# Optimization experiments

Hardware: AMD Instinct MI355X
Metric: run time of the kernel (lower is better)

The kernel has to match this reference:

```python
"""Hybrid diffusion / flow-matching backbone: DEPTH post-norm (DeepNorm) layers over latent
tokens, with an un-noised context prefix that shares the trunk weights.

Inputs:
  x      (BATCH, SEQ, D_MODEL)       noisy latent tokens, flattened grid of width GRID_W
  c      (BATCH, D_MODEL)            per-sample conditioning vector (timestep + pooled condition)
  ctx    (BATCH, CTX_LEN, D_MODEL)   context tokens (plain sequence, no grid, no position)
  c_ctx  (D_MODEL,)                  learned constant modulation vector for context tokens
  per-layer weights stacked on a leading DEPTH axis
Output:
  (BATCH, SEQ, D_MODEL) latent stream after DEPTH layers.

Each layer: adaLN-modulated token-mixing sub-layer made of three parallel branches
(2-D neighbourhood attention with relative-position bias, grouped-query attention with
qk-RMSNorm and 2-D axial rotary, short gated depthwise convolution) fed by one combined input
projection, each branch projected to D_MODEL, merged by per-channel sigmoid gates, then one
output projection; followed by an adaLN-modulated squared-ReLU MLP. Every sub-layer applies
x <- LayerNorm(alpha * x + gate * f(modulate(x))).
"""
import jax
import jax.numpy as jnp
from jax import lax

D_MODEL = 2048
BATCH = 16
SEQ = 2048
DEPTH = 2

GRID_W = 64
CTX_LEN = 256
HEAD_DIM = 128
BRANCH_W = D_MODEL // 2
NA_HEADS = BRANCH_W // HEAD_DIM
GQA_HEADS = BRANCH_W // HEAD_DIM
GQA_KV_HEADS = GQA_HEADS // 4
KV_W = GQA_KV_HEADS * HEAD_DIM
CONV_K = 3
MLP_HIDDEN = 4 * D_MODEL
N_BRANCH = 3
WIN_R = 8
WIN_C = 16
Q_BLOCK = 128
ROPE_THETA = 10000.0
NORM_EPS = 1e-6
NEG_INF = -1e30
ATTN_SCALE = HEAD_DIM ** -0.5
DN_ALPHA = (2 * DEPTH) ** 0.25
DN_BETA = (8 * DEPTH) ** -0.25

QA0 = 0
QB0 = QA0 + BRANCH_W
KA0 = QB0 + BRANCH_W
VA0 = KA0 + BRANCH_W
KB0 = VA0 + BRANCH_W
VB0 = KB0 + KV_W
CB0 = VB0 + KV_W
CC0 = CB0 + BRANCH_W
CX0 = CC0 + BRANCH_W
G0 = CX0 + BRANCH_W
IN_W = G0 + N_BRANCH * D_MODEL


def layer_norm(x):
    xf = x.astype(jnp.float32)
    mu = jnp.mean(xf, axis=-1, keepdims=True)
    var = jnp.mean(jnp.square(xf - mu), axis=-1, keepdims=True)
    return ((xf - mu) * lax.rsqrt(var + NORM_EPS)).astype(x.dtype)


def modulate(x, shift, scale):
    return layer_norm(x) * (1.0 + scale) + shift


def rms_norm(x, gain):
    xf = x.astype(jnp.float32)
    y = xf * lax.rsqrt(jnp.mean(jnp.square(xf), axis=-1, keepdims=True) + NORM_EPS)
    return y.astype(x.dtype) * gain


def split_heads(z, n_heads):
    b, n, _ = z.shape
    return z.reshape(b, n, n_heads, HEAD_DIM).transpose(0, 2, 1, 3)


def merge_heads(o):
    b, h, n, d = o.shape
    return o.transpose(0, 2, 1, 3).reshape(b, n, h * d)


def axial_rope_angles(n_tokens):
    t = jnp.arange(n_tokens)
    row = (t // GRID_W).astype(jnp.float32)
    col = (t % GRID_W).astype(jnp.float32)
    axis_dim = HEAD_DIM // 2
    freqs = ROPE_THETA ** (-jnp.arange(0, axis_dim, 2, dtype=jnp.float32) / axis_dim)
    return row[:, None] * freqs, col[:, None] * freqs


def rotate(x, ang):
    half = x.shape[-1] // 2
    x1, x2 = x[..., :half], x[..., half:]
    cos = jnp.cos(ang).astype(x.dtype)
    sin = jnp.sin(ang).astype(x.dtype)
    return jnp.concatenate([x1 * cos - x2 * sin, x1 * sin + x2 * cos], axis=-1)


def apply_axial_rope(x, ang_row, ang_col):
    half = HEAD_DIM // 2
    return jnp.concatenate([rotate(x[..., :half], ang_row), rotate(x[..., half:], ang_col)], axis=-1)


def grouped_attention(q, k, v):
    b, hq, n, d = q.shape
    hkv = k.shape[1]
    qg = q.reshape(b, hkv, hq // hkv, n, d)
    s = jnp.einsum('bkgqd,bksd->bkgqs', qg, k).astype(jnp.float32) * ATTN_SCALE
    p = jax.nn.softmax(s, axis=-1).astype(v.dtype)
    return jnp.einsum('bkgqs,bksd->bkgqd', p, v).reshape(b, hq, n, d)


def blocked_latent_attention(q, k, v, k_ctx, v_ctx):
    b, hq, s_len, d = q.shape
    hkv = k.shape[1]
    g = hq // hkv
    nb = s_len // Q_BLOCK
    k_all = jnp.concatenate([k, k_ctx], axis=2)
    v_all = jnp.concatenate([v, v_ctx], axis=2)
    qb = q.reshape(b, hkv, g, nb, Q_BLOCK, d).transpose(3, 0, 1, 2, 4, 5)

    def one_block(q_blk):
        sc = jnp.einsum('bkgqd,bksd->bkgqs', q_blk, k_all).astype(jnp.float32) * ATTN_SCALE
        p = jax.nn.softmax(sc, axis=-1).astype(v_all.dtype)
        return jnp.einsum('bkgqs,bksd->bkgqd', p, v_all)

    o = lax.map(one_block, qb)
    return o.transpose(1, 2, 3, 0, 4, 5).reshape(b, hq, s_len, d)


def neighbourhood_attention(q, k, v, k_ctx, v_ctx, rpb):
    b, h, s_len, d = q.shape
    rows = s_len // GRID_W
    wr = min(WIN_R, rows)
    r = jnp.arange(rows)
    row_start = jnp.clip(r - wr // 2, 0, rows - wr)
    key_rows = row_start[:, None] + jnp.arange(wr)[None, :]
    col = jnp.arange(GRID_W)
    col_start = jnp.clip(col - WIN_C // 2, 0, GRID_W - WIN_C)
    in_win = (col[None, :] >= col_start[:, None]) & (col[None, :] < col_start[:, None] + WIN_C)
    dr_idx = key_rows - r[:, None] + WIN_R - 1
    dc_idx = jnp.clip(col[None, :] - col[:, None], -(WIN_C - 1), WIN_C - 1) + WIN_C - 1
    bias = rpb[:, dr_idx[:, None, :, None], dc_idx[None, :, None, :]].astype(jnp.float32)
    bias = jnp.where(in_win[None, None, :, None, :], bias, NEG_INF)
    qg = q.reshape(b, h, rows, GRID_W, d)
    kg = k.reshape(b, h, rows, GRID_W, d)[:, :, key_rows]
    vg = v.reshape(b, h, rows, GRID_W, d)[:, :, key_rows]
    s_loc = jnp.einsum('bhrqd,bhrwkd->bhrqwk', qg, kg).astype(jnp.float32) * ATTN_SCALE + bias[None]
    n_loc = wr * GRID_W
    s_loc = s_loc.reshape(b, h, rows, GRID_W, n_loc)
    s_ctx = jnp.einsum('bhrqd,bhld->bhrql', qg, k_ctx).astype(jnp.float32) * ATTN_SCALE
    p = jax.nn.softmax(jnp.concatenate([s_loc, s_ctx], axis=-1), axis=-1).astype(v.dtype)
    p_loc = p[..., :n_loc].reshape(b, h, rows, GRID_W, wr, GRID_W)
    o = (jnp.einsum('bhrqwk,bhrwkd->bhrqd', p_loc, vg)
         + jnp.einsum('bhrql,bhld->bhrqd', p[..., n_loc:], v_ctx))
    return o.reshape(b, h, s_len, d)


def short_conv(u, w):
    return lax.conv_general_dilated(
        u, w[:, None, :], window_strides=(1,), padding=[(CONV_K // 2, CONV_K // 2)],
        dimension_numbers=('NWC', 'WIO', 'NWC'), feature_group_count=u.shape[-1])


def conv_branch(z, conv_w):
    b_gate, c_gate, u = z[..., CB0:CC0], z[..., CC0:CX0], z[..., CX0:G0]
    return b_gate * short_conv(c_gate * u, conv_w)


def merge_branches(z, o_na, o_gqa, y_conv, w_branch, w_o):
    g = jax.nn.sigmoid(z[..., G0:].astype(jnp.float32)).astype(z.dtype)
    g_na, g_gqa, g_conv = jnp.split(g, N_BRANCH, axis=-1)
    m = (g_na * (merge_heads(o_na) @ w_branch[0])
         + g_gqa * (merge_heads(o_gqa) @ w_branch[1])
         + g_conv * (y_conv @ w_branch[2]))
    return m @ w_o


def squared_relu_mlp(h, w_up, w_down):
    return jnp.square(jax.nn.relu(h @ w_up)) @ w_down


def token_mixer(h, hc, w_in, w_branch, w_o, rpb, q_gain, k_gain, conv_w, ang_row, ang_col, with_ctx_out):
    z = h @ w_in
    if with_ctx_out:
        zc = hc @ w_in
        zc_kv = zc[..., KA0:CB0]
    else:
        zc_kv = hc @ w_in[:, KA0:CB0]
    ka_c = split_heads(zc_kv[..., :BRANCH_W], NA_HEADS)
    va_c = split_heads(zc_kv[..., BRANCH_W:2 * BRANCH_W], NA_HEADS)
    kb_c = rms_norm(split_heads(zc_kv[..., 2 * BRANCH_W:2 * BRANCH_W + KV_W], GQA_KV_HEADS), k_gain)
    vb_c = split_heads(zc_kv[..., 2 * BRANCH_W + KV_W:], GQA_KV_HEADS)
    o_na = neighbourhood_attention(
        split_heads(z[..., QA0:QB0], NA_HEADS), split_heads(z[..., KA0:VA0], NA_HEADS),
        split_heads(z[..., VA0:KB0], NA_HEADS), ka_c, va_c, rpb)
    qb = apply_axial_rope(rms_norm(split_heads(z[..., QB0:KA0], GQA_HEADS), q_gain), ang_row, ang_col)
    kb = apply_axial_rope(rms_norm(split_heads(z[..., KB0:VB0], GQA_KV_HEADS), k_gain), ang_row, ang_col)
    o_gqa = blocked_latent_attention(qb, kb, split_heads(z[..., VB0:CB0], GQA_KV_HEADS), kb_c, vb_c)
    out = merge_branches(z, o_na, o_gqa, conv_branch(z, conv_w), w_branch, w_o)
    if not with_ctx_out:
        return out, None
    o_na_c = grouped_attention(split_heads(zc[..., QA0:QB0], NA_HEADS), ka_c, va_c)
    qb_c = rms_norm(split_heads(zc[..., QB0:KA0], GQA_HEADS), q_gain)
    o_gqa_c = grouped_attention(qb_c, kb_c, vb_c)
    out_c = merge_branches(zc, o_na_c, o_gqa_c, conv_branch(zc, conv_w), w_branch, w_o)
    return out, out_c


def setup_inputs(seed: int = 0) -> dict:
    key = jax.random.key(seed)
    ks = jax.random.split(key, 17)

    def nrm(k, shape, s):
        return jax.random.normal(k, shape, jnp.float32) * s

    return {
        'x': nrm(ks[0], (BATCH, SEQ, D_MODEL), 1.0),
        'c': nrm(ks[1], (BATCH, D_MODEL), 1.0),
        'ctx': nrm(ks[2], (BATCH, CTX_LEN, D_MODEL), 1.0),
        'c_ctx': nrm(ks[3], (D_MODEL,), 1.0),
        'w_mod': nrm(ks[4], (DEPTH, D_MODEL, 6 * D_MODEL), 0.5 * D_MODEL ** -0.5),
        'b_mod': nrm(ks[5], (DEPTH, 6 * D_MODEL), 0.02),
        'w_in': nrm(ks[6], (DEPTH, D_MODEL, IN_W), D_MODEL ** -0.5),
        'rpb': nrm(ks[7], (DEPTH, NA_HEADS, 2 * WIN_R - 1, 2 * WIN_C - 1), 0.1),
        'q_gain': 1.0 + nrm(ks[8], (DEPTH, HEAD_DIM), 0.02),
        'k_gain': 1.0 + nrm(ks[9], (DEPTH, HEAD_DIM), 0.02),
        'conv_w': nrm(ks[10], (DEPTH, CONV_K, BRANCH_W), CONV_K ** -0.5),
        'w_branch': nrm(ks[11], (DEPTH, N_BRANCH, BRANCH_W, D_MODEL), DN_BETA * BRANCH_W ** -0.5),
        'w_o': nrm(ks[12], (DEPTH, D_MODEL, D_MODEL), DN_BETA * D_MODEL ** -0.5),
        'w_up': nrm(ks[13], (DEPTH, D_MODEL, MLP_HIDDEN), D_MODEL ** -0.5),
        'w_down': nrm(ks[14], (DEPTH, MLP_HIDDEN, D_MODEL), DN_BETA * MLP_HIDDEN ** -0.5),
        'ln_g': 1.0 + nrm(ks[15], (DEPTH, 2, D_MODEL), 0.02),
        'ln_b': nrm(ks[16], (DEPTH, 2, D_MODEL), 0.02),
    }


def reference(x, c, ctx, c_ctx, w_mod, b_mod, w_in, rpb, q_gain, k_gain, conv_w,
              w_branch, w_o, w_up, w_down, ln_g, ln_b):
    ang_row, ang_col = axial_rope_angles(x.shape[1])
    c_act = jax.nn.silu(c)
    cc_act = jax.nn.silu(c_ctx)
    for l in range(DEPTH):
        with_ctx_out = l < DEPTH - 1
        mod = jnp.split((c_act @ w_mod[l] + b_mod[l])[:, None, :], 6, axis=-1)
        mod_c = jnp.split(cc_act @ w_mod[l] + b_mod[l], 6, axis=-1)
        h = modulate(x, mod[0], mod[1])
        hc = modulate(ctx, mod_c[0], mod_c[1])
        mix, mix_c = token_mixer(h, hc, w_in[l], w_branch[l], w_o[l], rpb[l], q_gain[l], k_gain[l],
                                 conv_w[l], ang_row, ang_col, with_ctx_out)
        x = layer_norm(DN_ALPHA * x + mod[2] * mix) * ln_g[l, 0] + ln_b[l, 0]
        h = modulate(x, mod[3], mod[4])
        x = layer_norm(DN_ALPHA * x + mod[5] * squared_relu_mlp(h, w_up[l], w_down[l])) * ln_g[l, 1] + ln_b[l, 1]
        if with_ctx_out:
            ctx = layer_norm(DN_ALPHA * ctx + mod_c[2] * mix_c) * ln_g[l, 0] + ln_b[l, 0]
            hc = modulate(ctx, mod_c[3], mod_c[4])
            ctx = layer_norm(DN_ALPHA * ctx + mod_c[5] * squared_relu_mlp(hc, w_up[l], w_down[l])) * ln_g[l, 1] + ln_b[l, 1]
    return x
```

## Files before the change

### kernel.hip

```cpp
#include <hip/hip_runtime.h>
#include <cstdio>
#include <cstdint>
#include <cmath>

#define LAS __attribute__((address_space(3)))
#define GAS __attribute__((address_space(1)))
typedef unsigned short bf16_t;
typedef short bf16x8 __attribute__((ext_vector_type(8)));
typedef short s16x4 __attribute__((ext_vector_type(4)));
typedef float f32x4 __attribute__((ext_vector_type(4)));
typedef float f32x2 __attribute__((ext_vector_type(2)));
typedef float f32x16 __attribute__((ext_vector_type(16)));
typedef unsigned u32x4 __attribute__((ext_vector_type(4)));
typedef unsigned u32x2 __attribute__((ext_vector_type(2)));

#ifndef MK_PER_PHASE
#define MK_PER_PHASE 0
#endif

constexpr int DM = 2048, NB = 16, SEQ = 2048, CTXL = 256, HD = 128, HID = 8192, DEPTH = 2;
constexpr int QA0 = 0, QB0 = 1024, KA0 = 2048, VA0 = 3072, KB0 = 4096, VB0 = 4352, CB0 = 4608, CC0 = 5632, CX0 = 6656, G0 = 7680, INW = 13824;
constexpr int NLAT = NB * SEQ, NCTX = NB * CTXL, MALL = NLAT + NCTX;
constexpr int CHROWS = 16384, PAN_CH = 64, PAN_LAT = 128, PAN_CTX = 16;
constexpr float LN_EPS = 1e-6f, DN_ALPHA = 1.4142135623730951f, ATT_SCALE = 0.08838834764831845f;
constexpr int MODW = 6 * DM;

constexpr size_t MiB = 1u << 20;
constexpr size_t WS_CTL = 0, CTL_ZERO_BYTES = 1 * MiB;
constexpr size_t WS_MOD = 1 * MiB;
constexpr size_t WS_ROPE = 3 * MiB;
constexpr size_t WS_W = 4 * MiB;
constexpr size_t W_IN = 0, W_BR = 54 * MiB, W_O = 66 * MiB, W_UP = 74 * MiB, W_DN = 106 * MiB, W_LAYER = 138 * MiB;
constexpr size_t WS_CTXS = 280 * MiB;
constexpr size_t WS_H = 312 * MiB;
constexpr size_t WS_ZC = 456 * MiB;
constexpr size_t WS_Z = 564 * MiB;
constexpr size_t WS_END = 996 * MiB;
static_assert(WS_W + 2 * W_LAYER <= WS_CTXS && WS_H + (size_t)MALL * DM * 2 <= WS_ZC && WS_ZC + (size_t)NCTX * INW * 2 <= WS_Z && WS_Z + (size_t)CHROWS * INW * 2 <= WS_END, "ws map");
static_assert((size_t)(CHROWS + NCTX) * HID * 2 <= WS_END - WS_Z, "U overlay");
constexpr int CW_TMO = 0, CW_BAR = 4096;

constexpr int RING_BYTES = 131072;
constexpr int SCR_BYTES = 139264;
constexpr int LDSCTL_OFF = SCR_BYTES, MISC_OFF = LDSCTL_OFF + 64;
constexpr int LDS_BYTES = 147456;

#define RLX_AGENT __ATOMIC_RELAXED, __HIP_MEMORY_SCOPE_AGENT
#define LDS_WAIT() asm volatile("s_waitcnt lgkmcnt(0)" ::: "memory")
#define VM_WAIT() asm volatile("s_waitcnt vmcnt(0)" ::: "memory")
__device__ __forceinline__ unsigned cvt_pk_bf16(float lo, float hi) { unsigned r; asm volatile("v_cvt_pk_bf16_f32 %0, %1, %2" : "=v"(r) : "v"(lo), "v"(hi)); return r; }
__device__ __forceinline__ float bflo(unsigned w) { return __uint_as_float(w << 16); }
__device__ __forceinline__ float bfhi(unsigned w) { return __uint_as_float(w & 0xffff0000u); }
__device__ __forceinline__ int lane_id_opaque() { int l; asm volatile("v_mbcnt_lo_u32_b32 %0, -1, 0\n\tv_mbcnt_hi_u32_b32 %0, -1, %0" : "=v"(l)); return l; }
__device__ __forceinline__ float shfl_xor_l(float v, int mask, int lane) { return __uint_as_float((unsigned)__builtin_amdgcn_ds_bpermute((lane ^ mask) << 2, (int)__float_as_uint(v))); }
__device__ __forceinline__ float wave_sum(float v, int lane) {
#pragma unroll
    for (int o = 1; o < 64; o <<= 1) v += shfl_xor_l(v, o, lane);
    return v;
}

#define XB_TMO      128
#define XB_XCNT(j)  (256  + 64 * (j))
#define XB_XSUB(j)  (1280 + 64 * (j))
#define XB_XGEN(j)  (2304 + 64 * (j))
#define XB_TOP      3328
#define XB_TOPGEN   3392
#define XCD_BAR_WORDS 3456
#define XB_SPIN_CAP (1u << 20)
__device__ __forceinline__ unsigned xb_ld(unsigned* p)              { return __hip_atomic_load(p, __ATOMIC_RELAXED, __HIP_MEMORY_SCOPE_AGENT); }
__device__ __forceinline__ unsigned xb_add(unsigned* p, unsigned v) { return __hip_atomic_fetch_add(p, v, __ATOMIC_RELAXED, __HIP_MEMORY_SCOPE_AGENT); }
__device__ __forceinline__ unsigned xb_xcc_id() { return (unsigned)__builtin_amdgcn_s_getreg((3 << 11) | 20) & 0xFu; }
#define XB_SPIN(cond, bar) do { unsigned _sp = 0; while (cond) { __builtin_amdgcn_s_sleep(1); \
    if ((++_sp & 255u) == 0u) { if (xb_ld(&(bar)[XB_TMO])) break; if (_sp > XB_SPIN_CAP) { atomicAdd(&(bar)[XB_TMO], 1u); break; } } } } while (0)
struct XcdBarrier { unsigned* bar; unsigned x; volatile LAS unsigned* st; };
__device__ __forceinline__ XcdBarrier xcd_barrier_post(unsigned* bar, volatile LAS unsigned* st) {
    XcdBarrier b; b.bar = bar; b.x = xb_xcc_id(); b.st = st;
    if (threadIdx.x == 0) (void)xb_add(&bar[XB_XCNT(b.x)], 1u);
    return b;
}
__device__ __forceinline__ void xcd_barrier_complete(unsigned* bar, unsigned x, unsigned& nloc, unsigned& nx) {
    const unsigned G = gridDim.x * gridDim.y * gridDim.z;
    unsigned sum, cnt, mine, sp = 0u;
    for (;;) {
        sum = 0u; cnt = 0u; mine = 0u;
#pragma unroll
        for (unsigned j = 0; j < 16; ++j) { const unsigned c = xb_ld(&bar[XB_XCNT(j)]); sum += c; cnt += (c > 0u) ? 1u : 0u; mine = (j == x) ? c : mine; }
        if (sum == G) break;
        __builtin_amdgcn_s_sleep(1);
        if ((++sp & 255u) == 0u) { if (xb_ld(&bar[XB_TMO])) break; if (sp > XB_SPIN_CAP) { atomicAdd(&bar[XB_TMO], 1u); break; } }
    }
    nloc = mine > 0u ? mine : 1u; nx = cnt > 0u ? cnt : 1u;
}
__device__ __forceinline__ void xcd_barrier(const XcdBarrier& b, const bool leader) {
    asm volatile("s_waitcnt vmcnt(0)" ::: "memory");
    __syncthreads();
    if (leader) {
        unsigned* bar = b.bar;
        __builtin_amdgcn_s_waitcnt(0);
        unsigned nloc = b.st[0], nx = b.st[1];
        if (nloc == 0u) { xcd_barrier_complete(bar, b.x, nloc, nx); b.st[0] = nloc; b.st[1] = nx; }
        const unsigned old = xb_add(&bar[XB_XSUB(b.x)], 1u);
        const unsigned gen = old / nloc;
        if (old + 1u == (gen + 1u) * nloc) {
            __builtin_amdgcn_fence(__ATOMIC_RELEASE, "agent");
            asm volatile("s_waitcnt vmcnt(0)" ::: "memory");
            const unsigned og = xb_add(&bar[XB_TOP], 1u);
            const unsigned tg = og / nx;
            if (og + 1u == (tg + 1u) * nx) xb_add(&bar[XB_TOPGEN], 1u);
            else XB_SPIN(xb_ld(&bar[XB_TOPGEN]) == tg, bar);
            __builtin_amdgcn_fence(__ATOMIC_ACQUIRE, "agent");
            xb_add(&bar[XB_XGEN(b.x)], 1u);
            asm volatile("s_waitcnt vmcnt(0)" ::: "memory");
        } else {
            XB_SPIN(xb_ld(&bar[XB_XGEN(b.x)]) == gen, bar);
            __builtin_amdgcn_fence(__ATOMIC_ACQUIRE, "agent");
            asm volatile("s_waitcnt vmcnt(0)" ::: "memory");
        }
    }
    __syncthreads();
}

namespace pg8 {
constexpr int BM = 256, BK = 64, HALF = 128, HTB = HALF * BK * 2, STAGE_BYTES = 8 * HTB;
__host__ __device__ __forceinline__ int lds_byte(int r, int c) { const int st = (r >> 4) * 2 + (c >> 5), rr = r & 15, cc = c & 31, ob = rr * 64 + cc * 2; return st * 1024 + (ob ^ (((ob >> 9) & 1) << 5)); }
__host__ __device__ __forceinline__ void stage_rc(int b, int& R, int& C) { const int st = b / 1024, sb = b % 1024, swz = sb ^ (((sb >> 9) & 1) << 5); R = (st >> 1) * 16 + swz / 64; C = (st & 1) * 32 + (swz % 64) / 2; }
__host__ __device__ __forceinline__ int perm32(int rho) { const int n = rho >> 4, i = rho & 15; return 8 * (i >> 2) + 4 * n + (i & 3); }
struct Unit { int pm, pn, seg; };
__device__ __forceinline__ void tile_map(int L, int nwg, int nM, int nN, int& pm, int& pn) {
    const int q = nwg / 8, r = nwg % 8, xcd = L % 8, off = L / 8;
    const int wgid = (xcd < r ? xcd * (q + 1) : r * (q + 1) + (xcd - r) * q) + off;
    const int nig = 8 * nN, gid = wgid / nig, fm = gid * 8, gsz = (nM - fm) < 8 ? (nM - fm) : 8;
    pm = fm + ((wgid % nig) % gsz); pn = (wgid % nig) / gsz;
}

template <class P>
__device__ __forceinline__ void gemm_phase(LAS unsigned char* lds, const P& p, const int tid) {
    const int wid = __builtin_amdgcn_readfirstlane(tid >> 6), lane = tid & 63, wr = wid >> 2, wc = wid & 3, fr = lane & 15, fq = lane >> 4;
    constexpr int nt = P::NT;
    unsigned voffA[2], voffB[2];
#pragma unroll
    for (int i = 0; i < 2; ++i) { int R, C; stage_rc(tid * 16 + i * 8192, R, C); const int Rb = P::PERM ? ((R & ~31) + perm32(R & 31)) : R;
        voffA[i] = (unsigned)(R * p.lda + C) * 2u; voffB[i] = (unsigned)(Rb * p.ldb + C) * 2u; }
    const size_t kstep = (size_t)(BK * 2);
    const size_t hstepA = (size_t)HALF * p.lda * 2, hstepB = (size_t)HALF * p.ldb * 2;
    const unsigned ldsw = (unsigned)wid * 1024u;
    const int aoff = lds_byte(wr * 64 + fr, fq * 8), boff = lds_byte(wc * 32 + fr, fq * 8);
#define PG8_SA(b, h) (((b) * 2 + (h)) * HTB)
#define PG8_SB(b, h) ((4 + (b) * 2 + (h)) * HTB)
#define PG8_STAGE(bufoff, gbase, voff) do { _Pragma("unroll") for (int _i = 0; _i < 2; ++_i) \
        __builtin_amdgcn_global_load_lds((const unsigned*)((const char*)(gbase) + (voff)[_i]), (LAS unsigned*)(lds + (bufoff) + ldsw + _i * 8192), 16, 0, 0); } while (0)
#define PG8_LDA(dst, b, h) do { _Pragma("unroll") for (int m = 0; m < 4; ++m) _Pragma("unroll") for (int k = 0; k < 2; ++k) dst[m][k] = *(const LAS bf16x8*)(lds + PG8_SA(b, h) + aoff + m * 2048 + k * 1024); } while (0)
#define PG8_LDB(dst, b, h) do { _Pragma("unroll") for (int n = 0; n < 2; ++n) _Pragma("unroll") for (int k = 0; k < 2; ++k) dst[n][k] = *(const LAS bf16x8*)(lds + PG8_SB(b, h) + boff + n * 2048 + k * 1024); } while (0)
#define PG8_MMA(ai, bj, At, Bt) do { __builtin_amdgcn_s_setprio(1); _Pragma("unroll") for (int m = 0; m < 4; ++m) _Pragma("unroll") for (int n = 0; n < 2; ++n) _Pragma("unroll") for (int k = 0; k < 2; ++k) \
        acc[ai][bj][m][n] = __builtin_amdgcn_mfma_f32_16x16x32_bf16(Bt[n][k], At[m][k], acc[ai][bj][m][n], 0, 0, 0); __builtin_amdgcn_s_setprio(0); } while (0)
#define PG8_WAIT_V(n) asm volatile("s_waitcnt vmcnt(" #n ")" ::: "memory")
#define PG8_WAIT_L(n) asm volatile("s_waitcnt lgkmcnt(" #n ")" ::: "memory")
#define PG8_BAR __builtin_amdgcn_s_barrier()
#define PG8_SCHED __builtin_amdgcn_sched_barrier(0)
    Unit cur, nxt; int ui = 0;
    if (!p.next(0, cur)) return;
    f32x4 acc[2][2][4][2];
#pragma unroll
    for (int a = 0; a < 2; ++a)
#pragma unroll
        for (int b = 0; b < 2; ++b)
#pragma unroll
            for (int m = 0; m < 4; ++m)
#pragma unroll
                for (int n = 0; n < 2; ++n) acc[a][b][m][n] = (f32x4){0.f, 0.f, 0.f, 0.f};
    bf16x8 At[4][2], B0[2][2], B1[2][2];
    const char* cA = p.a_ptr(cur); const char* cB = p.b_ptr(cur);
    PG8_STAGE(PG8_SB(0, 0), cB, voffB); PG8_STAGE(PG8_SB(0, 1), cB + hstepB, voffB); PG8_STAGE(PG8_SA(0, 0), cA, voffA); PG8_STAGE(PG8_SA(0, 1), cA + hstepA, voffA);
    if (wr == 1) PG8_BAR;
    PG8_WAIT_V(2); PG8_BAR;
    PG8_STAGE(PG8_SB(1, 0), cB + kstep, voffB); PG8_STAGE(PG8_SA(1, 0), cA + kstep, voffA); PG8_STAGE(PG8_SB(1, 1), cB + hstepB + kstep, voffB);
    PG8_WAIT_V(6); PG8_BAR;
    for (;;) {
        const bool has_next = p.next(ui + 1, nxt);
        const char* nA = has_next ? p.a_ptr(nxt) : cA; const char* nB = has_next ? p.b_ptr(nxt) : cB;
        for (int t = 0; t < nt; t += 2) {
            const bool last = (t == nt - 2);
            const char* a1 = cA + (size_t)(t + 1) * kstep;
            const char* a2 = last ? nA : cA + (size_t)(t + 2) * kstep; const char* b2 = last ? nB : cB + (size_t)(t + 2) * kstep;
            const char* a3 = a2 + kstep; const char* b3 = b2 + kstep;
            PG8_LDB(B0, 0, 0); PG8_LDB(B1, 0, 1); PG8_SCHED; PG8_LDA(At, 0, 0); PG8_STAGE(PG8_SA(1, 1), a1 + hstepA, voffA);
            PG8_WAIT_V(8); PG8_WAIT_L(0); PG8_BAR; PG8_MMA(0, 0, At, B0); PG8_MMA(0, 1, At, B1); PG8_BAR; PG8_SCHED;
            PG8_LDA(At, 0, 1); PG8_STAGE(PG8_SB(0, 0), b2, voffB); PG8_STAGE(PG8_SB(0, 1), b2 + hstepB, voffB); PG8_STAGE(PG8_SA(0, 0), a2, voffA);
            PG8_WAIT_V(8); PG8_WAIT_L(0); PG8_BAR; PG8_MMA(1, 0, At, B0); PG8_MMA(1, 1, At, B1); PG8_BAR; PG8_SCHED;
            PG8_LDB(B0, 1, 0); PG8_LDB(B1, 1, 1); PG8_SCHED; PG8_LDA(At, 1, 0); PG8_STAGE(PG8_SA(0, 1), a2 + hstepA, voffA);
            PG8_WAIT_V(8); PG8_WAIT_L(0); PG8_BAR; PG8_MMA(0, 0, At, B0); PG8_MMA(0, 1, At, B1); PG8_BAR; PG8_SCHED;
            PG8_LDA(At, 1, 1); PG8_STAGE(PG8_SB(1, 0), b3, voffB); PG8_STAGE(PG8_SB(1, 1), b3 + hstepB, voffB); PG8_STAGE(PG8_SA(1, 0), a3, voffA);
            PG8_WAIT_V(8); PG8_WAIT_L(0); PG8_BAR; PG8_MMA(1, 0, At, B0); PG8_MMA(1, 1, At, B1); PG8_BAR; PG8_SCHED;
        }
        if (wr == 0) PG8_BAR;
        p.epi(acc, cur, wr, wc, fr, fq);
        if (!has_next) break;
        if (!p.keep(cur)) {
#pragma unroll
            for (int a = 0; a < 2; ++a)
#pragma unroll
                for (int b = 0; b < 2; ++b)
#pragma unroll
                    for (int m = 0; m < 4; ++m)
#pragma unroll
                        for (int n = 0; n < 2; ++n) acc[a][b][m][n] = (f32x4){0.f, 0.f, 0.f, 0.f};
        }
        cur = nxt; cA = nA; cB = nB; ++ui;
        if (wr == 1) PG8_BAR;
    }
    PG8_WAIT_V(0);
    PG8_BAR;
#undef PG8_SA
#undef PG8_SB
#undef PG8_STAGE
#undef PG8_LDA
#undef PG8_LDB
#undef PG8_MMA
#undef PG8_WAIT_V
#undef PG8_WAIT_L
#undef PG8_BAR
#undef PG8_SCHED
}
}
using pg8::Unit;

struct TwoPart {
    int lat0, nNa, nMb, nNb, pn0b, G, c;
    __device__ __forceinline__ bool map(int L, Unit& u) const {
        const int nA = PAN_CH * nNa, nB = nMb * nNb; int pm, pn;
        if (L < nA) { pg8::tile_map(L, nA, PAN_CH, nNa, pm, pn); u.pm = lat0 + pm; u.pn = pn; return true; }
        if (L < nA + nB) { pg8::tile_map(L - nA, nB, nMb, nNb, pm, pn); u.pm = PAN_LAT + pm; u.pn = pn0b + pn; return true; }
        return false;
    }
};
__device__ __forceinline__ float sigmoid_c(float x) { x = fminf(fmaxf(x, -30.f), 30.f); return __builtin_amdgcn_rcpf(1.f + __builtin_amdgcn_exp2f(-1.4426950408889634f * x)); }

struct GInProj {
    static constexpr int NT = DM / 64; static constexpr bool PERM = true;
    const bf16_t* H; const bf16_t* W; bf16_t* Z; bf16_t* ZC; TwoPart tp; int lda, ldb;
    __device__ __forceinline__ bool next(int i, Unit& u) const { u.seg = 0; return tp.map(i * tp.G + tp.c, u); }
    __device__ __forceinline__ const char* a_ptr(const Unit& u) const { return (const char*)(H + (size_t)u.pm * 256 * DM); }
    __device__ __forceinline__ const char* b_ptr(const Unit& u) const { return (const char*)(W + (size_t)u.pn * 256 * DM); }
    __device__ __forceinline__ bool keep(const Unit&) const { return false; }
    __device__ __forceinline__ void epi(const f32x4 (&acc)[2][2][4][2], const Unit& u, int wr, int wc, int fr, int fq) const {
        bf16_t* base = (u.pm < PAN_LAT) ? Z + (size_t)(u.pm - tp.lat0) * 256 * INW : ZC + (size_t)(u.pm - PAN_LAT) * 256 * INW;
        const int row0 = wr * 64 + fr, col0 = u.pn * 256 + wc * 32 + 8 * fq; const bool gate = u.pn >= G0 / 256;
#pragma unroll
        for (int ai = 0; ai < 2; ++ai)
#pragma unroll
            for (int m = 0; m < 4; ++m) { bf16_t* rowp = base + (size_t)(row0 + ai * 128 + m * 16) * INW + col0;
#pragma unroll
                for (int bj = 0; bj < 2; ++bj) { f32x4 v0 = acc[ai][bj][m][0], v1 = acc[ai][bj][m][1];
                    if (gate) { v0 = (f32x4){sigmoid_c(v0[0]), sigmoid_c(v0[1]), sigmoid_c(v0[2]), sigmoid_c(v0[3])}; v1 = (f32x4){sigmoid_c(v1[0]), sigmoid_c(v1[1]), sigmoid_c(v1[2]), sigmoid_c(v1[3])}; }
                    u32x4 w; w.x = cvt_pk_bf16(v0[0], v0[1]); w.y = cvt_pk_bf16(v0[2], v0[3]); w.z = cvt_pk_bf16(v1[0], v1[1]); w.w = cvt_pk_bf16(v1[2], v1[3]);
                    *(u32x4*)(rowp + bj * 128) = w; } }
    }
};

struct GBranch {
    static constexpr int NT = 1024 / 64; static constexpr bool PERM = true;
    const bf16_t* Z; const bf16_t* ZC; const bf16_t* W; bf16_t* Hout; TwoPart tp; int lda, ldb;
    __device__ __forceinline__ bool next(int i, Unit& u) const { const int t = i / 3; u.seg = i - 3 * t; return tp.map(t * tp.G + tp.c, u); }
    __device__ __forceinline__ const bf16_t* zrow(const Unit& u) const { return (u.pm < PAN_LAT) ? Z + (size_t)(u.pm - tp.lat0) * 256 * INW : ZC + (size_t)(u.pm - PAN_LAT) * 256 * INW; }
    __device__ __forceinline__ const char* a_ptr(const Unit& u) const { return (const char*)(zrow(u) + (u.seg == 0 ? QA0 : (u.seg == 1 ? QB0 : CB0))); }
    __device__ __forceinline__ const char* b_ptr(const Unit& u) const { return (const char*)(W + (size_t)u.pn * 256 * 3072 + u.seg * 1024); }
    __device__ __forceinline__ bool keep(const Unit& u) const { return u.seg < 2; }
    __device__ __forceinline__ void epi(f32x4 (&acc)[2][2][4][2], const Unit& u, int wr, int wc, int fr, int fq) const {
        const bf16_t* zb = zrow(u) + G0; const int row0 = wr * 64 + fr, col0 = u.pn * 256 + wc * 32 + 8 * fq;
        const int seg = u.seg;
#pragma unroll
        for (int ai = 0; ai < 2; ++ai)
#pragma unroll
            for (int m = 0; m < 4; ++m) { const bf16_t* zr = zb + (size_t)(row0 + ai * 128 + m * 16) * INW + col0;
                if (seg < 2) {
#pragma unroll
                    for (int bj = 0; bj < 2; ++bj) { const u32x4 gp = *(const u32x4*)(zr + seg * 2048 + bj * 128), gn = *(const u32x4*)(zr + (seg + 1) * 2048 + bj * 128);
                        f32x4 r0, r1;
                        r0[0] = bflo(gp.x) * __builtin_amdgcn_rcpf(bflo(gn.x)); r0[1] = bfhi(gp.x) * __builtin_amdgcn_rcpf(bfhi(gn.x));
                        r0[2] = bflo(gp.y) * __builtin_amdgcn_rcpf(bflo(gn.y)); r0[3] = bfhi(gp.y) * __builtin_amdgcn_rcpf(bfhi(gn.y));
                        r1[0] = bflo(gp.z) * __builtin_amdgcn_rcpf(bflo(gn.z)); r1[1] = bfhi(gp.z) * __builtin_amdgcn_rcpf(bfhi(gn.z));
                        r1[2] = bflo(gp.w) * __builtin_amdgcn_rcpf(bflo(gn.w)); r1[3] = bfhi(gp.w) * __builtin_amdgcn_rcpf(bfhi(gn.w));
                        acc[ai][bj][m][0] *= r0; acc[ai][bj][m][1] *= r1; }
                } else {
                    bf16_t* orow = Hout + (size_t)(u.pm * 256 + row0 + ai * 128 + m * 16) * DM + col0;
#pragma unroll
                    for (int bj = 0; bj < 2; ++bj) { const u32x4 g = *(const u32x4*)(zr + 2 * 2048 + bj * 128);
                        const f32x4 v0 = acc[ai][bj][m][0] * (f32x4){bflo(g.x), bfhi(g.x), bflo(g.y), bfhi(g.y)}, v1 = acc[ai][bj][m][1] * (f32x4){bflo(g.z), bfhi(g.z), bflo(g.w), bfhi(g.w)};
                        u32x4 w; w.x = cvt_pk_bf16(v0[0], v0[1]); w.y = cvt_pk_bf16(v0[2], v0[3]); w.z = cvt_pk_bf16(v1[0], v1[1]); w.w = cvt_pk_bf16(v1[2], v1[3]);
                        *(u32x4*)(orow + bj * 128) = w; }
                }
                asm volatile("" ::: "memory"); }
    }
};

__device__ __forceinline__ void epi_residual(const f32x4 (&acc)[2][2][4][2], const float* res, float* out, const float* modv, int pn, int wr, int wc, int fr, int fq) {
    const int row0 = wr * 64 + fr, col0 = pn * 256 + wc * 32 + 4 * fq;
    f32x4 gv[2][2];
#pragma unroll
    for (int bj = 0; bj < 2; ++bj)
#pragma unroll
        for (int n = 0; n < 2; ++n) gv[bj][n] = *(const f32x4*)(modv + col0 + bj * 128 + n * 16);
#pragma unroll
    for (int ai = 0; ai < 2; ++ai)
#pragma unroll
        for (int m = 0; m < 4; ++m) { const size_t off = (size_t)(row0 + ai * 128 + m * 16) * DM + col0;
#pragma unroll
            for (int bj = 0; bj < 2; ++bj)
#pragma unroll
                for (int n = 0; n < 2; ++n) { const f32x4 r = *(const f32x4*)(res + off + bj * 128 + n * 16);
                    *(f32x4*)(out + off + bj * 128 + n * 16) = r * DN_ALPHA + gv[bj][n] * acc[ai][bj][m][n]; }
            asm volatile("" ::: "memory"); }
}
struct GRes {
    static constexpr bool PERM = false;
    const bf16_t* A_lat; const bf16_t* A_ctx;
    int a_lat0; const bf16_t* W; const float* res_lat; const float* res_ctx; float* out_lat; float* out_ctx; const float* mod; int modj; TwoPart tp; int lda, ldb;
    __device__ __forceinline__ bool nextu(int i, Unit& u) const { u.seg = 0; return tp.map(i * tp.G + tp.c, u); }
    __device__ __forceinline__ const char* a_ptr(const Unit& u) const { return (const char*)((u.pm < PAN_LAT) ? A_lat + (size_t)(u.pm - a_lat0) * 256 * lda : A_ctx + (size_t)(u.pm - PAN_LAT) * 256 * lda); }
    __device__ __forceinline__ const char* b_ptr(const Unit& u) const { return (const char*)(W + (size_t)u.pn * 256 * ldb); }
    __device__ __forceinline__ bool keep(const Unit&) const { return false; }
    __device__ __forceinline__ void epi(const f32x4 (&acc)[2][2][4][2], const Unit& u, int wr, int wc, int fr, int fq) const {
        if (u.pm < PAN_LAT) epi_residual(acc, res_lat + (size_t)u.pm * 256 * DM, out_lat + (size_t)u.pm * 256 * DM, mod + (size_t)(u.pm >> 3) * MODW + modj * DM, u.pn, wr, wc, fr, fq);
        else epi_residual(acc, res_ctx + (size_t)(u.pm - PAN_LAT) * 256 * DM, out_ctx + (size_t)(u.pm - PAN_LAT) * 256 * DM, mod + (size_t)16 * MODW + modj * DM, u.pn, wr, wc, fr, fq);
    }
};
struct GWo : GRes { static constexpr int NT = DM / 64; __device__ __forceinline__ bool next(int i, Unit& u) const { return nextu(i, u); } };
struct GDown : GRes { static constexpr int NT = HID / 64; __device__ __forceinline__ bool next(int i, Unit& u) const { return nextu(i, u); } };

struct GUp {
    static constexpr int NT = DM / 64; static constexpr bool PERM = true;
    const bf16_t* H; const bf16_t* W; bf16_t* U; TwoPart tp; int lda, ldb;
    __device__ __forceinline__ bool next(int i, Unit& u) const { u.seg = 0; return tp.map(i * tp.G + tp.c, u); }
    __device__ __forceinline__ const char* a_ptr(const Unit& u) const { return (const char*)(H + (size_t)u.pm * 256 * DM); }
    __device__ __forceinline__ const char* b_ptr(const Unit& u) const { return (const char*)(W + (size_t)u.pn * 256 * DM); }
    __device__ __forceinline__ bool keep(const Unit&) const { return false; }
    __device__ __forceinline__ void epi(const f32x4 (&acc)[2][2][4][2], const Unit& u, int wr, int wc, int fr, int fq) const {
        bf16_t* base = U + (size_t)((u.pm < PAN_LAT) ? (u.pm - tp.lat0) : (PAN_CH + u.pm - PAN_LAT)) * 256 * HID;
        const int row0 = wr * 64 + fr, col0 = u.pn * 256 + wc * 32 + 8 * fq;
#pragma unroll
        for (int ai = 0; ai < 2; ++ai)
#pragma unroll
            for (int m = 0; m < 4; ++m) { bf16_t* rowp = base + (size_t)(row0 + ai * 128 + m * 16) * HID + col0;
#pragma unroll
                for (int bj = 0; bj < 2; ++bj) { f32x4 v0 = acc[ai][bj][m][0], v1 = acc[ai][bj][m][1];
                    v0 = __builtin_elementwise_max(v0, (f32x4){0.f, 0.f, 0.f, 0.f}); v1 = __builtin_elementwise_max(v1, (f32x4){0.f, 0.f, 0.f, 0.f}); v0 = v0 * v0; v1 = v1 * v1;
                    u32x4 w; w.x = cvt_pk_bf16(v0[0], v0[1]); w.y = cvt_pk_bf16(v0[2], v0[3]); w.z = cvt_pk_bf16(v1[0], v1[1]); w.w = cvt_pk_bf16(v1[2], v1[3]);
                    *(u32x4*)(rowp + bj * 128) = w; } }
    }
};

namespace att {
constexpr int NW = 8, QBLK = 32, KVBLK = 64, LDZ = INW;
constexpr float SCALE = ATT_SCALE, THR = 8.f, NEG = -1e30f;
constexpr int SHM_V = 16384, SHM_K = 16384, OFF_WS = 65536, OFF_TAB = OFF_WS + 2048, LDS_ATTN = OFF_TAB + 15 * 512;
static_assert(LDS_ATTN <= SCR_BYTES, "attention LDS");
struct AUnit { const bf16_t* Q; const bf16_t* P0; const bf16_t* P1; int nfirst, NT, vofs; int r0, lo; const float* rpb; };
#define KSWZ(row, colB) ((row) * 256 + ((colB) ^ (((row) & 7) << 4)))
#define SBAR() __builtin_amdgcn_sched_barrier(0)
__device__ __forceinline__ int crow(int r, int hi) { return (r & 3) + 8 * (r >> 2) + 4 * hi; }
__device__ __forceinline__ void partialSM(f32x16& p0, f32x16& p1, float& m_reg, float& mn, float& alpha) {
  constexpr float C = SCALE * 1.4426950408889634f;
  float pmax = p0[0];
#pragma unroll
  for (int r = 1; r < 16; ++r) pmax = fmaxf(pmax, p0[r]);
#pragma unroll
  for (int r = 0; r < 16; ++r) pmax = fmaxf(pmax, p1[r]);
  { auto rr = __builtin_amdgcn_permlane32_swap(__float_as_uint(pmax), __float_as_uint(pmax), false, false);
    pmax = fmaxf(__uint_as_float(rr[0]), __uint_as_float(rr[1])); }
  if (__builtin_expect(__all(pmax - m_reg <= THR / SCALE), 1)) { mn = m_reg; alpha = 1.f; }
  else { mn = fmaxf(m_reg, pmax); alpha = __builtin_amdgcn_exp2f((m_reg - mn) * C); m_reg = mn; }
  float mnC = -mn * C;
#pragma unroll
  for (int r = 0; r < 16; ++r) p0[r] = fmaf(p0[r], C, mnC);
#pragma unroll
  for (int r = 0; r < 16; ++r) p1[r] = fmaf(p1[r], C, mnC);
#pragma unroll
  for (int r = 0; r < 16; ++r) p0[r] = __builtin_amdgcn_exp2f(p0[r]);
}
__device__ __forceinline__ void finishSM(f32x16& p0, f32x16& p1, float alpha, float& l_reg, bf16x8& pa0, bf16x8& pa1, bf16x8& pa2, bf16x8& pa3) {
#pragma unroll
  for (int r = 0; r < 16; ++r) p1[r] = __builtin_amdgcn_exp2f(p1[r]);
  float ps = 0;
#pragma unroll
  for (int r = 0; r < 16; ++r) ps += p0[r];
#pragma unroll
  for (int r = 0; r < 16; ++r) ps += p1[r];
  { auto rr = __builtin_amdgcn_permlane32_swap(__float_as_uint(ps), __float_as_uint(ps), false, false);
    ps = __uint_as_float(rr[0]) + __uint_as_float(rr[1]); }
  l_reg = l_reg * alpha + ps;
#define PK4(P, BASE, OUT) do { unsigned a0 = cvt_pk_bf16(P[BASE + 0], P[BASE + 1]), a1 = cvt_pk_bf16(P[BASE + 2], P[BASE + 3]);   \
    unsigned b0 = cvt_pk_bf16(P[BASE + 4], P[BASE + 5]), b1 = cvt_pk_bf16(P[BASE + 6], P[BASE + 7]);                              \
    auto r0 = __builtin_amdgcn_permlane32_swap(a0, b0, false, false); auto r1 = __builtin_amdgcn_permlane32_swap(a1, b1, false, false); \
    u32x4 w = {r0[0], r1[0], r0[1], r1[1]}; OUT = *reinterpret_cast<bf16x8*>(&w); } while (0)
  PK4(p0, 0, pa0); PK4(p0, 8, pa1); PK4(p1, 0, pa2); PK4(p1, 8, pa3);
#undef PK4
}
__device__ __forceinline__ void qkt(f32x16& p0, f32x16& p1, const char* Ks, const bf16x8* qr, int r32, int hi) {
  p0 = f32x16{}; p1 = f32x16{};
#pragma unroll
  for (int d0 = 0; d0 < 8; ++d0) { int cb = (d0 * 16 + hi * 8) * 2;
    bf16x8 b0 = *reinterpret_cast<const bf16x8*>(Ks + KSWZ(r32, cb));
    bf16x8 b1 = *reinterpret_cast<const bf16x8*>(Ks + KSWZ(32 + r32, cb));
    p0 = __builtin_amdgcn_mfma_f32_32x32x16_bf16(b0, qr[d0], p0, 0, 0, 0);
    p1 = __builtin_amdgcn_mfma_f32_32x32x16_bf16(b1, qr[d0], p1, 0, 0, 0); }
}
__device__ __forceinline__ int v_st(int k, int c) { const int kk = (k & ~0xC) | ((k & 4) << 1) | ((k & 8) >> 1); return ((kk >> 3) * 4 + (c >> 5)) * 512 + ((kk & 7) * 32 + (c & 31)) * 2; }
__device__ __forceinline__ int v_rd_base(int lane) { return ((lane & 3) << 3) | (((lane >> 2) & 3) << 6) | (((lane >> 4) & 1) << 5) | (((lane >> 5) & 1) << 8); }
constexpr int v_rd_off(int d0, int ks, int half) { return d0 * 512 + ks * 4096 + half * 2048; }
template <int OFF> __device__ __forceinline__ s16x4 tr_read(int vb) {
  s16x4 r; asm volatile("ds_read_b64_tr_b16 %0, %1 offset:%2" : "=&v"(r) : "v"(vb), "i"(OFF) : "memory"); return r;
}
template <int D0> __device__ __forceinline__ void pv_one(f32x16& od, int vb, bf16x8 pa0, bf16x8 pa1, bf16x8 pa2, bf16x8 pa3) {
  const s16x4 l0 = tr_read<v_rd_off(D0, 0, 0)>(vb), h0 = tr_read<v_rd_off(D0, 0, 1)>(vb), l1 = tr_read<v_rd_off(D0, 1, 0)>(vb), h1 = tr_read<v_rd_off(D0, 1, 1)>(vb);
  const s16x4 l2 = tr_read<v_rd_off(D0, 2, 0)>(vb), h2 = tr_read<v_rd_off(D0, 2, 1)>(vb), l3 = tr_read<v_rd_off(D0, 3, 0)>(vb), h3 = tr_read<v_rd_off(D0, 3, 1)>(vb);
  asm volatile("s_waitcnt lgkmcnt(0)" ::: "memory"); SBAR();
#define PK(L, H) (bf16x8){L[0], L[1], L[2], L[3], H[0], H[1], H[2], H[3]}
  od = __builtin_amdgcn_mfma_f32_32x32x16_bf16(pa0, PK(l0, h0), od, 0, 0, 0);
  od = __builtin_amdgcn_mfma_f32_32x32x16_bf16(pa1, PK(l1, h1), od, 0, 0, 0);
  od = __builtin_amdgcn_mfma_f32_32x32x16_bf16(pa2, PK(l2, h2), od, 0, 0, 0);
  od = __builtin_amdgcn_mfma_f32_32x32x16_bf16(pa3, PK(l3, h3), od, 0, 0, 0);
#undef PK
}
__device__ __forceinline__ void pv_d0(f32x16* o, int vb, bf16x8 pa0, bf16x8 pa1, bf16x8 pa2, bf16x8 pa3) {
  pv_one<0>(o[0], vb, pa0, pa1, pa2, pa3); pv_one<1>(o[1], vb, pa0, pa1, pa2, pa3); pv_one<2>(o[2], vb, pa0, pa1, pa2, pa3); pv_one<3>(o[3], vb, pa0, pa1, pa2, pa3);
}
__device__ __forceinline__ void na_fix(f32x16& p0, f32x16& p1, int j, int lo, int qrow, int rsq, const float* tabl  , int cs4  ) {
  if (j < 4) return;
  const int kr = lo + (j - 4);
  if (kr < rsq || kr >= rsq + 8) {
#pragma unroll
    for (int r = 0; r < 16; ++r) { p0[r] = NEG; p1[r] = NEG; }
    return;
  }
  const float* tb = tabl + (kr - qrow + 7) * 128;
#pragma unroll
  for (int r = 0; r < 16; ++r) { const int kcc = (r & 3) + 8 * (r >> 2);
    const float b0 = tb[kcc], b1 = tb[kcc + 32];
    p0[r] = ((unsigned)(kcc - cs4) < 16u) ? p0[r] + b0 : NEG; p1[r] = ((unsigned)(kcc + 32 - cs4) < 16u) ? p1[r] + b1 : NEG; }
}

template <bool NA>
__device__ __forceinline__ void attn_unit(const AUnit& U, char* lds, int tid) {
  asm volatile("" : "+v"(tid));
  const int wid = tid >> 6, lane = tid & 63, r32 = lane & 31, hi = lane >> 5;
  char* V_lds = lds; char* K_lds = lds + 2 * SHM_V;
  float* ws = (float*)(lds + OFF_WS) + wid * 64; float* li_l = ws; float* al_l = ws + 32;
  float* tab = (float*)(lds + OFF_TAB);
  float m_reg = NEG, l_reg = 0; f32x16 o[4] = {}; bf16x8 qr[8];
  const bf16_t* Qw = U.Q + (size_t)(wid * QBLK + r32) * LDZ + hi * 8;
#pragma unroll
  for (int d0 = 0; d0 < 8; ++d0) qr[d0] = *reinterpret_cast<const bf16x8*>(Qw + d0 * 16);
  int qrow = 0, rsq = 0, cs4 = 0; const float* tabl = tab;
  if constexpr (NA) {
    const int wu = __builtin_amdgcn_readfirstlane(wid);
    qrow = U.r0 + (wu >> 1); rsq = min(max(qrow - 4, 0), 24);
    const int qc = (wu & 1) * 32 + r32, cs = min(max(qc - 8, 0), 48);
    cs4 = cs - 4 * hi;
    tabl = tab + (4 * hi - qc + 64);
    for (int e = tid; e < 15 * 128; e += 512) { const int dri = e >> 7, dc = (e & 127) - 64; tab[e] = (dc >= -15 && dc <= 15) ? U.rpb[dri * 31 + dc + 15] * (1.0f / SCALE) : 0.f; }
  }
  const int sr = tid >> 4, sc = (tid & 15) * 8, vst0 = v_st(sr, sc), vst1 = v_st(32 + sr, sc);
  const int vb0 = (int)(uintptr_t)V_lds + v_rd_base(lane);
  struct { bf16x8 vs0, vs1, ks0, ks1; } sr_[1];
  const int nfirst = U.nfirst, vofs = U.vofs; const bf16_t* P0 = U.P0; const bf16_t* P1 = U.P1;
#define TILEP(j) (((j) < nfirst ? P0 + (size_t)(j) * 64 * LDZ : P1 + (size_t)((j) - nfirst) * 64 * LDZ) + (size_t)sr * LDZ + sc)
#define SLOAD(i, j) do { const bf16_t* kp_ = TILEP(j); sr_[i].vs0 = *reinterpret_cast<const bf16x8*>(kp_ + vofs); sr_[i].vs1 = *reinterpret_cast<const bf16x8*>(kp_ + 32 * LDZ + vofs); \
    sr_[i].ks0 = *reinterpret_cast<const bf16x8*>(kp_); sr_[i].ks1 = *reinterpret_cast<const bf16x8*>(kp_ + 32 * LDZ); } while (0)
#define SWRITE(b, i) do { *(bf16x8*)(V_lds + (b) * SHM_V + vst0) = sr_[i].vs0; *(bf16x8*)(V_lds + (b) * SHM_V + vst1) = sr_[i].vs1; int kc_ = sc * 2; \
    *(bf16x8*)(K_lds + (b) * SHM_K + KSWZ(sr, kc_)) = sr_[i].ks0; *(bf16x8*)(K_lds + (b) * SHM_K + KSWZ(32 + sr, kc_)) = sr_[i].ks1; } while (0)
#define SWAIT() asm volatile("s_waitcnt vmcnt(0)" ::: "memory")
#define RESC(a) do { if (__any((a) < 1.f)) { if (hi == 0) al_l[r32] = (a); asm volatile("s_waitcnt lgkmcnt(0)" ::: "memory"); \
    _Pragma("unroll") for (int d = 0; d < 4; ++d) _Pragma("unroll") for (int r = 0; r < 16; ++r) o[d][r] *= al_l[crow(r, hi)]; } } while (0)
#define NAFIX(PA, PB, j) do { if constexpr (NA) na_fix(PA, PB, (j), U.lo, qrow, rsq, tabl, cs4); } while (0)
  f32x16 pA0, pA1, pB0, pB1; float mnA, mnB, alA, alB; bf16x8 pa0, pa1, pa2, pa3; const int NT = U.NT;
  constexpr int SE = 0, SO = 0;
  SLOAD(SE, 0); asm volatile("s_waitcnt vmcnt(0)" ::: "memory"); SWRITE(0, SE); __syncthreads();
  qkt(pA0, pA1, K_lds, qr, r32, hi); NAFIX(pA0, pA1, 0); partialSM(pA0, pA1, m_reg, mnA, alA);
  SLOAD(SO, 1);
  SWAIT(); SWRITE(1, SO); __syncthreads();
  for (int j = 1; j + 1 < NT; j += 2) {
    SBAR(); qkt(pB0, pB1, K_lds + SHM_K, qr, r32, hi);
    finishSM(pA0, pA1, alA, l_reg, pa0, pa1, pa2, pa3); SBAR();
    SLOAD(SE, j + 1); SBAR();
    pv_d0(o, vb0, pa0, pa1, pa2, pa3); NAFIX(pB0, pB1, j); partialSM(pB0, pB1, m_reg, mnB, alB);
    __syncthreads(); SWAIT(); SWRITE(0, SE);
    RESC(alB); __syncthreads();
    SBAR(); qkt(pA0, pA1, K_lds, qr, r32, hi);
    finishSM(pB0, pB1, alB, l_reg, pa0, pa1, pa2, pa3); SBAR();
    SLOAD(SO, j + 2); SBAR();
    pv_d0(o, vb0 + SHM_V, pa0, pa1, pa2, pa3); NAFIX(pA0, pA1, j + 1); partialSM(pA0, pA1, m_reg, mnA, alA);
    __syncthreads(); SWAIT(); SWRITE(1, SO);
    RESC(alA); __syncthreads();
  }
  SBAR(); qkt(pB0, pB1, K_lds + SHM_K, qr, r32, hi);
  finishSM(pA0, pA1, alA, l_reg, pa0, pa1, pa2, pa3); SBAR();
  pv_d0(o, vb0, pa0, pa1, pa2, pa3); NAFIX(pB0, pB1, NT - 1); partialSM(pB0, pB1, m_reg, mnB, alB);
  __syncthreads(); RESC(alB);
  finishSM(pB0, pB1, alB, l_reg, pa0, pa1, pa2, pa3); SBAR();
  pv_d0(o, vb0 + SHM_V, pa0, pa1, pa2, pa3);
  if (hi == 0) li_l[r32] = l_reg; asm volatile("s_waitcnt lgkmcnt(0)" ::: "memory");
  float rli[16];
#pragma unroll
  for (int r = 0; r < 16; ++r) rli[r] = __builtin_amdgcn_rcpf(li_l[crow(r, hi)]);
  __syncthreads();
  bf16_t* ost = (bf16_t*)(lds + wid * 8192);
#pragma unroll
  for (int r = 0; r < 16; ++r) { const int orow = crow(r, hi);
#pragma unroll
    for (int d0 = 0; d0 < 4; ++d0) { const unsigned w = cvt_pk_bf16(o[d0][r] * rli[r], 0.f); ost[orow * 128 + d0 * 32 + r32] = (bf16_t)(w & 0xffffu); } }
  asm volatile("s_waitcnt lgkmcnt(0)" ::: "memory");
  bf16_t* Ow = (bf16_t*)U.Q + (size_t)(wid * QBLK) * LDZ;
#pragma unroll
  for (int i = 0; i < 8; ++i) { const int id = i * 64 + lane, row = id >> 4, c16 = id & 15;
    *(u32x4*)(Ow + (size_t)row * LDZ + c16 * 8) = *(const u32x4*)(ost + row * 128 + c16 * 8); }
  __syncthreads();
#undef TILEP
#undef SLOAD
#undef SWRITE
#undef SWAIT
#undef RESC
#undef NAFIX
}
}

struct Args { const float* in[17]; float* out; unsigned char* ws; int ph_lo, ph_hi; };
static_assert(sizeof(Args) == 17 * 8 + 8 + 8 + 8, "Args has no padding");


__device__ __forceinline__ void transpose_item(const float* W, int N, bf16_t* WT, int ldt, LAS float* scr, int kb, int nb, int lane) {
    const int k0 = 64 * kb, n0 = 32 * nb;
#pragma unroll 8
    for (int i = 0; i < 32; ++i) { const int kk = 2 * i + (lane >> 5); scr[kk * 33 + (lane & 31)] = W[(size_t)(k0 + kk) * N + n0 + (lane & 31)]; }
    LDS_WAIT(); asm volatile("" ::: "memory");
    const int c = lane & 7;
#pragma unroll
    for (int j = 0; j < 4; ++j) { const int n = (lane >> 3) + 8 * j; const LAS float* s = scr + (8 * c) * 33 + n;
        u32x4 o; o.x = cvt_pk_bf16(s[0 * 33], s[1 * 33]); o.y = cvt_pk_bf16(s[2 * 33], s[3 * 33]); o.z = cvt_pk_bf16(s[4 * 33], s[5 * 33]); o.w = cvt_pk_bf16(s[6 * 33], s[7 * 33]);
        *(u32x4*)(WT + (size_t)(n0 + n) * ldt + k0 + 8 * c) = o; }
    LDS_WAIT(); asm volatile("" ::: "memory");
}

__device__ __forceinline__ void row_stats(const f32x4 (&v)[8], float& mean, float& rstd, int lane) {
    float s = 0.f;
#pragma unroll
    for (int j = 0; j < 8; ++j) s += (v[j].x + v[j].y) + (v[j].z + v[j].w);
    mean = wave_sum(s, lane) * (1.f / DM); float s2 = 0.f;
#pragma unroll
    for (int j = 0; j < 8; ++j) { const f32x4 d = v[j] - mean; s2 += (d.x * d.x + d.y * d.y) + (d.z * d.z + d.w * d.w); }
    rstd = 1.0f / sqrtf(wave_sum(s2, lane) * (1.f / DM) + LN_EPS);
}
template <int MODE>
__device__ __forceinline__ void ln_row(const float* src, float* dst, bf16_t* hrow, const float* g, const float* b, const float* shift, const float* scale, int lane) {
    f32x4 v[8];
#pragma unroll
    for (int j = 0; j < 8; ++j) v[j] = ((const f32x4*)src)[lane + 64 * j];
    float mean, rstd; row_stats(v, mean, rstd, lane);
    if (MODE >= 1) {
#pragma unroll
        for (int j = 0; j < 8; ++j) { const f32x4 gg = ((const f32x4*)g)[lane + 64 * j], bb = ((const f32x4*)b)[lane + 64 * j]; v[j] = (v[j] - mean) * rstd * gg + bb; ((f32x4*)dst)[lane + 64 * j] = v[j]; }
        if (MODE == 2) return;
        row_stats(v, mean, rstd, lane);
    }
#pragma unroll
    for (int j = 0; j < 8; ++j) { const f32x4 sc = ((const f32x4*)scale)[lane + 64 * j], sh = ((const f32x4*)shift)[lane + 64 * j];
        const f32x4 h = (v[j] - mean) * rstd * (sc + 1.0f) + sh; u32x2 w; w.x = cvt_pk_bf16(h.x, h.y); w.y = cvt_pk_bf16(h.z, h.w); ((u32x2*)hrow)[lane + 64 * j] = w; }
}

__device__ __forceinline__ void load16(const bf16_t* p, float (&v)[16]) {
    const u32x4 a = *(const u32x4*)p, b = *(const u32x4*)(p + 8);
    v[0] = bflo(a.x); v[1] = bfhi(a.x); v[2] = bflo(a.y); v[3] = bfhi(a.y); v[4] = bflo(a.z); v[5] = bfhi(a.z); v[6] = bflo(a.w); v[7] = bfhi(a.w);
    v[8] = bflo(b.x); v[9] = bfhi(b.x); v[10] = bflo(b.y); v[11] = bfhi(b.y); v[12] = bflo(b.z); v[13] = bfhi(b.z); v[14] = bflo(b.w); v[15] = bfhi(b.w);
}
__device__ __forceinline__ void store16(bf16_t* p, const float (&v)[16]) {
    u32x4 a, b; a.x = cvt_pk_bf16(v[0], v[1]); a.y = cvt_pk_bf16(v[2], v[3]); a.z = cvt_pk_bf16(v[4], v[5]); a.w = cvt_pk_bf16(v[6], v[7]);
    b.x = cvt_pk_bf16(v[8], v[9]); b.y = cvt_pk_bf16(v[10], v[11]); b.z = cvt_pk_bf16(v[12], v[13]); b.w = cvt_pk_bf16(v[14], v[15]);
    *(u32x4*)p = a; *(u32x4*)(p + 8) = b;
}
__device__ __forceinline__ void qk_norm_rope(bf16_t* p, const float* gain, const float* ropec, const float* ropes, int pos, int lane) {
    float v[16]; load16(p, v);
    float ss = 0.f;
#pragma unroll
    for (int j = 0; j < 16; ++j) ss += v[j] * v[j];
    ss += shfl_xor_l(ss, 1, lane); ss += shfl_xor_l(ss, 2, lane); ss += shfl_xor_l(ss, 4, lane);
    const float rinv = 1.0f / sqrtf(ss * (1.f / 128.f) + LN_EPS);
    const int l8 = lane & 7;
#pragma unroll
    for (int j = 0; j < 16; ++j) v[j] = v[j] * rinv * gain[l8 * 16 + j];
    if (pos >= 0) {
        const int ti = ((l8 & 4) ? 32 + (pos & 63) : (pos >> 6)) * 32 + 16 * (l8 & 1);
#pragma unroll
        for (int j = 0; j < 16; ++j) { const float pr = shfl_xor_l(v[j], 2, lane); const float c = ropec[ti + j], s = ropes[ti + j]; v[j] = v[j] * c + ((l8 & 2) ? pr : -pr) * s; }
    }
    store16(p, v);
}
__device__ __forceinline__ void prep_row(bf16_t* zr, int pos, int seqlen, bool rope, bool do_q, bool do_conv, const float* qg, const float* kg, const float* cw, const float* ropec, const float* ropes, int lane) {
    if (do_q) qk_norm_rope(zr + QB0 + lane * 16, qg, ropec, ropes, rope ? pos : -1, lane);
    if (lane < 16) qk_norm_rope(zr + KB0 + lane * 16, kg, ropec, ropes, rope ? pos : -1, lane);
    if (do_conv) {
        const int ch = lane * 16; float bg[16], c1[16], u1[16], accv[16];
        load16(zr + CB0 + ch, bg); load16(zr + CC0 + ch, c1); load16(zr + CX0 + ch, u1);
#pragma unroll
        for (int j = 0; j < 16; ++j) accv[j] = cw[1024 + ch + j] * (c1[j] * u1[j]);
        if (pos > 0) { load16(zr - INW + CC0 + ch, c1); load16(zr - INW + CX0 + ch, u1);
#pragma unroll
            for (int j = 0; j < 16; ++j) accv[j] += cw[ch + j] * (c1[j] * u1[j]); }
        if (pos < seqlen - 1) { load16(zr + INW + CC0 + ch, c1); load16(zr + INW + CX0 + ch, u1);
#pragma unroll
            for (int j = 0; j < 16; ++j) accv[j] += cw[2048 + ch + j] * (c1[j] * u1[j]); }
#pragma unroll
        for (int j = 0; j < 16; ++j) accv[j] *= bg[j];
        store16(zr + CB0 + ch, accv);
    }
}

typedef const __attribute__((address_space(4))) Args* KArgs;
#define PHASE_CTX \
    KArgs ap = (KArgs)__builtin_amdgcn_kernarg_segment_ptr(); asm volatile("" : "+s"(ap)); \
    const int lane = lane_id_opaque(); const int wave = wave_s; int tid = wave_s * 64 + lane; asm volatile("" : "+v"(tid)); \
    const int G = gridDim.x, bx = blockIdx.x, vcu = (G % 8 == 0) ? (bx % 8) * (G / 8) + bx / 8 : bx; \
    const int gw = vcu * 8 + wave, NGW = G * 8; \
    unsigned char* ws = ap->ws; (void)lane; (void)gw; (void)NGW;
#define WSP(T, off) ((T*)(ws + (off)))

__global__ void __launch_bounds__(512, 2) mk_fwd(Args args) {
    extern __shared__ __attribute__((aligned(16))) unsigned char lds[];
    LAS unsigned char* const ldsl = (LAS unsigned char*)lds;
    {
        const int t0 = threadIdx.x;
        for (int u = t0; u < (LDS_BYTES - LDSCTL_OFF) / 4; u += 512) ((LAS unsigned*)(ldsl + LDSCTL_OFF))[u] = 0u;
    }
    __syncthreads();
    const int wave_s = __builtin_amdgcn_readfirstlane((int)threadIdx.x >> 6);
    const int lo = args.ph_lo, hi = args.ph_hi;
    XcdBarrier bar; bar.bar = (unsigned*)(args.ws + WS_CTL) + CW_BAR; bar.x = 0; bar.st = (volatile LAS unsigned*)(ldsl + MISC_OFF + 32);
    if (hi - lo > 1) bar = xcd_barrier_post((unsigned*)(args.ws + WS_CTL) + CW_BAR, (volatile LAS unsigned*)(ldsl + MISC_OFF + 32));
    int pid = 0;
#define PHASE_BEGIN if (lo <= pid && pid < hi) { PHASE_CTX
#define PHASE_END   if (pid + 1 < hi) xcd_barrier(bar, tid == 0); } ++pid;

    PHASE_BEGIN
    {
        const float* c_in = ap->in[1]; const float* cctx_in = ap->in[3]; const float* w_mod = ap->in[4]; const float* b_mod = ap->in[5];
        float* MOD = WSP(float, WS_MOD); float* ROPEC = WSP(float, WS_ROPE); float* ROPES = ROPEC + 96 * 32;
        if (bx < 192) {
            const int l = bx / 96, n0 = (bx % 96) * 128;
            LAS float* cact = (LAS float*)ldsl;
            for (int i = tid; i < 17 * DM; i += 512) { const int b = i >> 11, k = i & 2047; const float v = (b < 16) ? c_in[b * DM + k] : cctx_in[k]; cact[i] = v / (1.0f + __expf(-v)); }
            __syncthreads();
            const int c4 = tid & 31, kg = tid >> 5;
            f32x4 acc[17];
#pragma unroll
            for (int b = 0; b < 17; ++b) acc[b] = (f32x4){0.f, 0.f, 0.f, 0.f};
            const float* wp = w_mod + ((size_t)l * DM + kg * 128) * MODW + n0 + 4 * c4;
            for (int kk = 0; kk < 128; kk += 4) {
                const f32x4 w0 = *(const f32x4*)(wp + (size_t)(kk + 0) * MODW), w1 = *(const f32x4*)(wp + (size_t)(kk + 1) * MODW), w2 = *(const f32x4*)(wp + (size_t)(kk + 2) * MODW), w3 = *(const f32x4*)(wp + (size_t)(kk + 3) * MODW);
#pragma unroll
                for (int b = 0; b < 17; ++b) { const f32x4 a = *(const LAS f32x4*)(cact + b * DM + kg * 128 + kk); acc[b] += w0 * a.x + w1 * a.y + w2 * a.z + w3 * a.w; }
            }
            __syncthreads();
            LAS float* part = (LAS float*)ldsl;
            const int tid2 = wave_s * 64 + lane_id_opaque(), c4b = tid2 & 31, kgb = tid2 >> 5;
#pragma unroll
            for (int b = 0; b < 17; ++b) *(LAS f32x4*)(part + (kgb * 17 + b) * 128 + 4 * c4b) = acc[b];
            __syncthreads();
            for (int o = tid2; o < 17 * 128; o += 512) { const int b = o >> 7, n = o & 127; float sacc = b_mod[l * MODW + n0 + n];
#pragma unroll
                for (int g = 0; g < 16; ++g) sacc += part[(g * 17 + b) * 128 + n];
                MOD[((size_t)l * 17 + b) * MODW + n0 + n] = sacc; }
            __syncthreads();
        } else if (bx == 192) {
            for (int i = tid; i < 96 * 32; i += 512) { const int pos = i >> 5, fi = i & 31; const float p = (float)(pos < 32 ? pos : pos - 32);
                const float freq = powf(10000.0f, -(float)(2 * fi) / 64.0f); const float ang = p * freq; ROPEC[i] = cosf(ang); ROPES[i] = sinf(ang); }
        }
        const float* w_in = ap->in[6]; const float* w_branch = ap->in[11]; const float* w_o = ap->in[12]; const float* w_up = ap->in[13]; const float* w_down = ap->in[14];
        LAS float* scr = (LAS float*)(ldsl + wave * 16384);
        constexpr int I_IN = (DM / 64) * (INW / 32), I_BR = (1024 / 64) * (DM / 32), I_O = (DM / 64) * (DM / 32), I_UP = (DM / 64) * (HID / 32), I_DN = (HID / 64) * (DM / 32);
        constexpr int I_LAYER = I_IN + 3 * I_BR + I_O + I_UP + I_DN;
        for (int it = gw; it < 2 * I_LAYER; it += NGW) {
            const int l = it / I_LAYER; int r = it - l * I_LAYER; unsigned char* wl = ws + WS_W + (size_t)l * W_LAYER;
            if (r < I_IN) { transpose_item(w_in + (size_t)l * DM * INW, INW, (bf16_t*)(wl + W_IN), DM, scr, r / (INW / 32), r % (INW / 32), lane); continue; } r -= I_IN;
            if (r < 3 * I_BR) { const int i = r / I_BR, rr = r % I_BR; transpose_item(w_branch + ((size_t)l * 3 + i) * 1024 * DM, DM, (bf16_t*)(wl + W_BR) + i * 1024, 3072, scr, rr / (DM / 32), rr % (DM / 32), lane); continue; } r -= 3 * I_BR;
            if (r < I_O) { transpose_item(w_o + (size_t)l * DM * DM, DM, (bf16_t*)(wl + W_O), DM, scr, r / (DM / 32), r % (DM / 32), lane); continue; } r -= I_O;
            if (r < I_UP) { transpose_item(w_up + (size_t)l * DM * HID, HID, (bf16_t*)(wl + W_UP), DM, scr, r / (HID / 32), r % (HID / 32), lane); continue; } r -= I_UP;
            transpose_item(w_down + (size_t)l * HID * DM, DM, (bf16_t*)(wl + W_DN), HID, scr, r / (DM / 32), r % (DM / 32), lane);
        }
    }
    PHASE_END

    PHASE_BEGIN
    {
        const float* x_in = ap->in[0]; const float* ctx_in = ap->in[2]; const float* MOD = WSP(float, WS_MOD); bf16_t* H = WSP(bf16_t, WS_H);
        for (int m = gw; m < MALL; m += NGW) {
            const bool lat = m < NLAT; const int bi = lat ? (m >> 11) : 16;
            const float* src = lat ? x_in + (size_t)m * DM : ctx_in + (size_t)(m - NLAT) * DM;
            const float* md = MOD + (size_t)bi * MODW;
            ln_row<0>(src, nullptr, H + (size_t)m * DM, nullptr, nullptr, md, md + DM, lane);
        }
    }
    PHASE_END

    for (int l = 0; l < DEPTH; ++l) {
        const bool with_ctx = (l == 0);
        for (int ch = 0; ch < 2; ++ch) {
            const bool ctx_here = (ch == 0);
            PHASE_BEGIN
            {
                GInProj P; P.H = WSP(bf16_t, WS_H); P.W = (const bf16_t*)(ws + WS_W + (size_t)l * W_LAYER + W_IN); P.Z = WSP(bf16_t, WS_Z); P.ZC = WSP(bf16_t, WS_ZC); P.lda = DM; P.ldb = DM;
                P.tp = TwoPart{ch * PAN_CH, INW / 256, ctx_here ? PAN_CTX : 0, with_ctx ? INW / 256 : (CB0 - KA0) / 256, with_ctx ? 0 : KA0 / 256, G, bx};
                pg8::gemm_phase<GInProj>(ldsl, P, tid);
            }
            PHASE_END
            PHASE_BEGIN
            {
                const float* qg = ap->in[8] + l * 128; const float* kg = ap->in[9] + l * 128; const float* cw = ap->in[10] + (size_t)l * 3 * 1024;
                const float* ROPEC = WSP(float, WS_ROPE); const float* ROPES = ROPEC + 96 * 32; bf16_t* Z = WSP(bf16_t, WS_Z); bf16_t* ZC = WSP(bf16_t, WS_ZC);
                const int nrows = CHROWS + (ctx_here ? NCTX : 0);
                for (int m = gw; m < nrows; m += NGW) {
                    if (m < CHROWS) prep_row(Z + (size_t)m * INW, m & 2047, SEQ, true, true, true, qg, kg, cw, ROPEC, ROPES, lane);
                    else { const int mc = m - CHROWS; prep_row(ZC + (size_t)mc * INW, mc & 255, CTXL, false, with_ctx, with_ctx, qg, kg, cw, ROPEC, ROPES, lane); }
                }
            }
            PHASE_END
            PHASE_BEGIN
            {
                bf16_t* Z = WSP(bf16_t, WS_Z); bf16_t* ZC = WSP(bf16_t, WS_ZC); const float* rpb = ap->in[7];
                const int n_dense = 512 + ((with_ctx && ctx_here) ? 256 : 0);
                for (int id = bx; id < n_dense; id += G) {
                    att::AUnit A; A.r0 = 0; A.lo = 0; A.rpb = nullptr;
                    if (id < 512) {
                        const int bl = id >> 6, qh = (id >> 3) & 7, qb = id & 7, b = ch * 8 + bl;
                        A.Q = Z + ((size_t)(bl * SEQ + qb * 256) * INW + QB0 + qh * 128);
                        A.P0 = Z + ((size_t)(bl * SEQ) * INW + KB0 + (qh >> 2) * 128); A.P1 = ZC + ((size_t)(b * CTXL) * INW + KB0 + (qh >> 2) * 128);
                        A.nfirst = 32; A.NT = 36; A.vofs = VB0 - KB0;
                    } else {
                        const int i2 = id - 512, b = i2 >> 4, hh = i2 & 15; const bf16_t* zb = ZC + (size_t)(b * CTXL) * INW;
                        if (hh < 8) { A.Q = zb + QA0 + hh * 128; A.P0 = zb + KA0 + hh * 128; A.vofs = VA0 - KA0; }
                        else { const int qh = hh - 8; A.Q = zb + QB0 + qh * 128; A.P0 = zb + KB0 + (qh >> 2) * 128; A.vofs = VB0 - KB0; }
                        A.P1 = A.P0; A.nfirst = 4; A.NT = 4;
                    }
                    att::attn_unit<false>(A, (char*)lds, tid);
                }
                for (int id = bx; id < 512; id += G) {
                    int bl, h, r0;
                    if (id < 384) { bl = id / 48; const int rem = id % 48; h = rem / 6; r0 = 4 + 4 * (rem % 6); }
                    else { const int i2 = id - 384; bl = i2 >> 4; h = (i2 >> 1) & 7; r0 = (i2 & 1) ? 28 : 0; }
                    const int b = ch * 8 + bl; const bool edge = (r0 == 0 || r0 == 28); const int lo_ = (r0 == 0) ? 0 : (r0 == 28 ? 24 : r0 - 4);
                    att::AUnit A; A.Q = Z + ((size_t)(bl * SEQ + r0 * 64) * INW + QA0 + h * 128);
                    A.P0 = ZC + ((size_t)(b * CTXL) * INW + KA0 + h * 128); A.P1 = Z + ((size_t)(bl * SEQ + lo_ * 64) * INW + KA0 + h * 128);
                    A.nfirst = 4; A.NT = 4 + (edge ? 8 : 12); A.vofs = VA0 - KA0; A.r0 = r0; A.lo = lo_; A.rpb = rpb + ((size_t)l * 8 + h) * 15 * 31;
                    att::attn_unit<true>(A, (char*)lds, tid);
                }
            }
            PHASE_END
            PHASE_BEGIN
            {
                GBranch P; P.Z = WSP(bf16_t, WS_Z); P.ZC = WSP(bf16_t, WS_ZC); P.W = (const bf16_t*)(ws + WS_W + (size_t)l * W_LAYER + W_BR); P.Hout = WSP(bf16_t, WS_H); P.lda = INW; P.ldb = 3072;
                P.tp = TwoPart{ch * PAN_CH, DM / 256, (with_ctx && ctx_here) ? PAN_CTX : 0, DM / 256, 0, G, bx};
                pg8::gemm_phase<GBranch>(ldsl, P, tid);
            }
            PHASE_END
            PHASE_BEGIN
            {
                GWo P; P.A_lat = WSP(bf16_t, WS_H); P.A_ctx = P.A_lat + (size_t)NLAT * DM; P.a_lat0 = 0; P.W = (const bf16_t*)(ws + WS_W + (size_t)l * W_LAYER + W_O); P.lda = DM; P.ldb = DM;
                P.res_lat = (l == 0) ? ap->in[0] : (const float*)ap->out; P.res_ctx = ap->in[2]; P.out_lat = ap->out; P.out_ctx = WSP(float, WS_CTXS); P.mod = WSP(float, WS_MOD) + (size_t)l * 17 * MODW; P.modj = 2;
                P.tp = TwoPart{ch * PAN_CH, DM / 256, (with_ctx && ctx_here) ? PAN_CTX : 0, DM / 256, 0, G, bx};
                pg8::gemm_phase<GWo>(ldsl, P, tid);
            }
            PHASE_END
        }
        PHASE_BEGIN
        {
            const int nrows = with_ctx ? MALL : NLAT; const float* g = ap->in[15] + (size_t)(l * 2 + 0) * DM; const float* bb = ap->in[16] + (size_t)(l * 2 + 0) * DM;
            float* OUT = ap->out; float* CTXS = WSP(float, WS_CTXS); bf16_t* H = WSP(bf16_t, WS_H); const float* MODL = WSP(float, WS_MOD) + (size_t)l * 17 * MODW;
            for (int m = gw; m < nrows; m += NGW) {
                const bool lat = m < NLAT; const int bi = lat ? (m >> 11) : 16;
                float* row = lat ? OUT + (size_t)m * DM : CTXS + (size_t)(m - NLAT) * DM; const float* md = MODL + (size_t)bi * MODW;
                ln_row<1>(row, row, H + (size_t)m * DM, g, bb, md + 3 * DM, md + 4 * DM, lane);
            }
        }
        PHASE_END
        for (int ch = 0; ch < 2; ++ch) {
            const bool ctx_here = (ch == 0) && with_ctx;
            PHASE_BEGIN
            {
                GUp P; P.H = WSP(bf16_t, WS_H); P.W = (const bf16_t*)(ws + WS_W + (size_t)l * W_LAYER + W_UP); P.U = WSP(bf16_t, WS_Z); P.lda = DM; P.ldb = DM;
                P.tp = TwoPart{ch * PAN_CH, HID / 256, ctx_here ? PAN_CTX : 0, HID / 256, 0, G, bx};
                pg8::gemm_phase<GUp>(ldsl, P, tid);
            }
            PHASE_END
            PHASE_BEGIN
            {
                GDown P; P.A_lat = WSP(bf16_t, WS_Z); P.A_ctx = P.A_lat + (size_t)CHROWS * HID; P.a_lat0 = ch * PAN_CH; P.W = (const bf16_t*)(ws + WS_W + (size_t)l * W_LAYER + W_DN); P.lda = HID; P.ldb = HID;
                P.res_lat = ap->out; P.res_ctx = WSP(float, WS_CTXS); P.out_lat = ap->out; P.out_ctx = WSP(float, WS_CTXS); P.mod = WSP(float, WS_MOD) + (size_t)l * 17 * MODW; P.modj = 5;
                P.tp = TwoPart{ch * PAN_CH, DM / 256, ctx_here ? PAN_CTX : 0, DM / 256, 0, G, bx};
                pg8::gemm_phase<GDown>(ldsl, P, tid);
            }
            PHASE_END
        }
        PHASE_BEGIN
        {
            const int nrows = with_ctx ? MALL : NLAT; const float* g = ap->in[15] + (size_t)(l * 2 + 1) * DM; const float* bb = ap->in[16] + (size_t)(l * 2 + 1) * DM;
            float* OUT = ap->out; float* CTXS = WSP(float, WS_CTXS); bf16_t* H = WSP(bf16_t, WS_H); const float* MODN = WSP(float, WS_MOD) + (size_t)(l + 1) * 17 * MODW;
            for (int m = gw; m < nrows; m += NGW) {
                const bool lat = m < NLAT; const int bi = lat ? (m >> 11) : 16;
                float* row = lat ? OUT + (size_t)m * DM : CTXS + (size_t)(m - NLAT) * DM;
                if (l + 1 < DEPTH) { const float* md = MODN + (size_t)bi * MODW; ln_row<1>(row, row, H + (size_t)m * DM, g, bb, md, md + DM, lane); }
                else ln_row<2>(row, row, nullptr, g, bb, nullptr, nullptr, lane);
            }
        }
        PHASE_END
    }
#undef PHASE_BEGIN
#undef PHASE_END
}
constexpr int N_PHASES = 2 + DEPTH * (2 * 5 + 1 + 2 * 2 + 1);

extern "C" void kernel_launch(void* const* d_in, const int* in_sizes, int n_in, void* d_out, int out_size, void* d_ws, size_t ws_size, hipStream_t stream) {
    static int grid = 0;
    if (grid == 0) {
        if (n_in != 17 || in_sizes[0] != NLAT * DM || out_size != NLAT * DM || ws_size < WS_END) { fprintf(stderr, "kernel_launch: shape / workspace mismatch (ws %zu, need %zu)\n", ws_size, (size_t)WS_END); grid = -1; return; }
        int dev = 0, cus = 0, per_cu = 0;
        if (hipGetDevice(&dev) != hipSuccess || hipDeviceGetAttribute(&cus, hipDeviceAttributeMultiprocessorCount, dev) != hipSuccess) { grid = -1; return; }
        if (hipFuncSetAttribute((const void*)mk_fwd, hipFuncAttributeMaxDynamicSharedMemorySize, LDS_BYTES) != hipSuccess) { fprintf(stderr, "kernel_launch: hipFuncSetAttribute failed\n"); grid = -1; return; }
        if (hipOccupancyMaxActiveBlocksPerMultiprocessor(&per_cu, (const void*)mk_fwd, 512, LDS_BYTES) != hipSuccess || per_cu < 1) fprintf(stderr, "kernel_launch: occupancy query says %d\n", per_cu);
        (void)hipGetLastError();
        grid = cus;
    }
    if (grid < 0) return;
    if (hipMemsetAsync((char*)d_ws + WS_CTL, 0, CTL_ZERO_BYTES, stream) != hipSuccess) return;
    Args a{};
    for (int i = 0; i < 17; ++i) a.in[i] = (const float*)d_in[i];
    a.out = (float*)d_out; a.ws = (unsigned char*)d_ws;
#if MK_PER_PHASE
    for (int p = 0; p < N_PHASES; ++p) { a.ph_lo = p; a.ph_hi = p + 1; hipLaunchKernelGGL(mk_fwd, dim3(grid), dim3(512), LDS_BYTES, stream, a); }
#else
    a.ph_lo = 0; a.ph_hi = N_PHASES;
    hipLaunchKernelGGL(mk_fwd, dim3(grid), dim3(512), LDS_BYTES, stream, a);
#endif
    const hipError_t le = hipPeekAtLastError();
    if (le != hipSuccess) fprintf(stderr, "kernel_launch: launch failed: %s\n", hipGetErrorName(le));
}
```

Before: 11.46 ms.

## Defer post-norm LayerNorm write into next residual GEMM epilogue via row stats

The LayerNorm phases no longer write the normalized fp32 residual back. They store per-row mean/rstd, and the next residual GEMM epilogue (W_o or MLP down) applies the normalization, gain and bias (pre-scaled by alpha) while reading the raw residual. The LN phases are also restructured into contiguous row ranges per wave, with double-buffered row loads and cached gain, bias and modulation vectors. A PROBE_DUP compile flag adds optional dry-run repeats of phases for timing, off by default. This removes a full fp32 residual store per LN phase at the cost of extra stats traffic and a more complex epilogue.

```diff
diff --git a/kernel.hip b/kernel.hip
--- a/kernel.hip
+++ b/kernel.hip
@@ -14,6 +14,9 @@
 typedef unsigned u32x4 __attribute__((ext_vector_type(4)));
 typedef unsigned u32x2 __attribute__((ext_vector_type(2)));
 
+#ifndef PROBE_DUP
+#define PROBE_DUP 0
+#endif
 #ifndef MK_PER_PHASE
 #define MK_PER_PHASE 0
 #endif
@@ -29,6 +32,7 @@
 constexpr size_t WS_CTL = 0, CTL_ZERO_BYTES = 1 * MiB;
 constexpr size_t WS_MOD = 1 * MiB;
 constexpr size_t WS_ROPE = 3 * MiB;
+constexpr size_t WS_STATS = 3 * MiB + 512 * 1024;
 constexpr size_t WS_W = 4 * MiB;
 constexpr size_t W_IN = 0, W_BR = 54 * MiB, W_O = 66 * MiB, W_UP = 74 * MiB, W_DN = 106 * MiB, W_LAYER = 138 * MiB;
 constexpr size_t WS_CTXS = 280 * MiB;
@@ -237,12 +241,13 @@
 
 struct GInProj {
     static constexpr int NT = DM / 64; static constexpr bool PERM = true;
-    const bf16_t* H; const bf16_t* W; bf16_t* Z; bf16_t* ZC; TwoPart tp; int lda, ldb;
+    const bf16_t* H; const bf16_t* W; bf16_t* Z; bf16_t* ZC; TwoPart tp; int lda, ldb, dry;
     __device__ __forceinline__ bool next(int i, Unit& u) const { u.seg = 0; return tp.map(i * tp.G + tp.c, u); }
     __device__ __forceinline__ const char* a_ptr(const Unit& u) const { return (const char*)(H + (size_t)u.pm * 256 * DM); }
     __device__ __forceinline__ const char* b_ptr(const Unit& u) const { return (const char*)(W + (size_t)u.pn * 256 * DM); }
     __device__ __forceinline__ bool keep(const Unit&) const { return false; }
     __device__ __forceinline__ void epi(const f32x4 (&acc)[2][2][4][2], const Unit& u, int wr, int wc, int fr, int fq) const {
+        if (PROBE_DUP && dry) return;
         bf16_t* base = (u.pm < PAN_LAT) ? Z + (size_t)(u.pm - tp.lat0) * 256 * INW : ZC + (size_t)(u.pm - PAN_LAT) * 256 * INW;
         const int row0 = wr * 64 + fr, col0 = u.pn * 256 + wc * 32 + 8 * fq; const bool gate = u.pn >= G0 / 256;
 #pragma unroll
@@ -259,13 +264,14 @@
 
 struct GBranch {
     static constexpr int NT = 1024 / 64; static constexpr bool PERM = true;
-    const bf16_t* Z; const bf16_t* ZC; const bf16_t* W; bf16_t* Hout; TwoPart tp; int lda, ldb;
+    const bf16_t* Z; const bf16_t* ZC; const bf16_t* W; bf16_t* Hout; TwoPart tp; int lda, ldb, dry;
     __device__ __forceinline__ bool next(int i, Unit& u) const { const int t = i / 3; u.seg = i - 3 * t; return tp.map(t * tp.G + tp.c, u); }
     __device__ __forceinline__ const bf16_t* zrow(const Unit& u) const { return (u.pm < PAN_LAT) ? Z + (size_t)(u.pm - tp.lat0) * 256 * INW : ZC + (size_t)(u.pm - PAN_LAT) * 256 * INW; }
     __device__ __forceinline__ const char* a_ptr(const Unit& u) const { return (const char*)(zrow(u) + (u.seg == 0 ? QA0 : (u.seg == 1 ? QB0 : CB0))); }
     __device__ __forceinline__ const char* b_ptr(const Unit& u) const { return (const char*)(W + (size_t)u.pn * 256 * 3072 + u.seg * 1024); }
     __device__ __forceinline__ bool keep(const Unit& u) const { return u.seg < 2; }
     __device__ __forceinline__ void epi(f32x4 (&acc)[2][2][4][2], const Unit& u, int wr, int wc, int fr, int fq) const {
+        if (PROBE_DUP && dry) return;
         const bf16_t* zb = zrow(u) + G0; const int row0 = wr * 64 + fr, col0 = u.pn * 256 + wc * 32 + 8 * fq;
         const int seg = u.seg;
 #pragma unroll
@@ -293,35 +299,46 @@
     }
 };
 
-__device__ __forceinline__ void epi_residual(const f32x4 (&acc)[2][2][4][2], const float* res, float* out, const float* modv, int pn, int wr, int wc, int fr, int fq) {
+template <bool LNRES>
+__device__ __forceinline__ void epi_residual(const f32x4 (&acc)[2][2][4][2], const float* res, float* out, const float* modv, const float* stats, const float* lg, const float* lb, int pn, int wr, int wc, int fr, int fq) {
     const int row0 = wr * 64 + fr, col0 = pn * 256 + wc * 32 + 4 * fq;
-    f32x4 gv[2][2];
+    f32x4 gv[2][2], gl[2][2], bl[2][2];
 #pragma unroll
     for (int bj = 0; bj < 2; ++bj)
 #pragma unroll
-        for (int n = 0; n < 2; ++n) gv[bj][n] = *(const f32x4*)(modv + col0 + bj * 128 + n * 16);
+        for (int n = 0; n < 2; ++n) { gv[bj][n] = *(const f32x4*)(modv + col0 + bj * 128 + n * 16);
+            if (LNRES) { gl[bj][n] = *(const f32x4*)(lg + col0 + bj * 128 + n * 16) * DN_ALPHA; bl[bj][n] = *(const f32x4*)(lb + col0 + bj * 128 + n * 16) * DN_ALPHA; } }
 #pragma unroll
     for (int ai = 0; ai < 2; ++ai)
 #pragma unroll
-        for (int m = 0; m < 4; ++m) { const size_t off = (size_t)(row0 + ai * 128 + m * 16) * DM + col0;
+        for (int m = 0; m < 4; ++m) { const int rr = row0 + ai * 128 + m * 16; const size_t off = (size_t)rr * DM + col0;
+            f32x2 st = (f32x2){0.f, 1.f}; if (LNRES) st = *(const f32x2*)(stats + 2 * rr);
 #pragma unroll
             for (int bj = 0; bj < 2; ++bj)
 #pragma unroll
                 for (int n = 0; n < 2; ++n) { const f32x4 r = *(const f32x4*)(res + off + bj * 128 + n * 16);
-                    *(f32x4*)(out + off + bj * 128 + n * 16) = r * DN_ALPHA + gv[bj][n] * acc[ai][bj][m][n]; }
+                    f32x4 o;
+                    if (LNRES) o = ((r - st.x) * st.y) * gl[bj][n] + bl[bj][n] + gv[bj][n] * acc[ai][bj][m][n];
+                    else o = r * DN_ALPHA + gv[bj][n] * acc[ai][bj][m][n];
+                    *(f32x4*)(out + off + bj * 128 + n * 16) = o; }
             asm volatile("" ::: "memory"); }
 }
 struct GRes {
     static constexpr bool PERM = false;
     const bf16_t* A_lat; const bf16_t* A_ctx;
-    int a_lat0; const bf16_t* W; const float* res_lat; const float* res_ctx; float* out_lat; float* out_ctx; const float* mod; int modj; TwoPart tp; int lda, ldb;
+    int a_lat0; const bf16_t* W; const float* res_lat; const float* res_ctx; float* out_lat; float* out_ctx; const float* mod; int modj; TwoPart tp; int lda, ldb, dry;
+    const float* stats; const float* lg; const float* lb; int lnres;
     __device__ __forceinline__ bool nextu(int i, Unit& u) const { u.seg = 0; return tp.map(i * tp.G + tp.c, u); }
     __device__ __forceinline__ const char* a_ptr(const Unit& u) const { return (const char*)((u.pm < PAN_LAT) ? A_lat + (size_t)(u.pm - a_lat0) * 256 * lda : A_ctx + (size_t)(u.pm - PAN_LAT) * 256 * lda); }
     __device__ __forceinline__ const char* b_ptr(const Unit& u) const { return (const char*)(W + (size_t)u.pn * 256 * ldb); }
     __device__ __forceinline__ bool keep(const Unit&) const { return false; }
     __device__ __forceinline__ void epi(const f32x4 (&acc)[2][2][4][2], const Unit& u, int wr, int wc, int fr, int fq) const {
-        if (u.pm < PAN_LAT) epi_residual(acc, res_lat + (size_t)u.pm * 256 * DM, out_lat + (size_t)u.pm * 256 * DM, mod + (size_t)(u.pm >> 3) * MODW + modj * DM, u.pn, wr, wc, fr, fq);
-        else epi_residual(acc, res_ctx + (size_t)(u.pm - PAN_LAT) * 256 * DM, out_ctx + (size_t)(u.pm - PAN_LAT) * 256 * DM, mod + (size_t)16 * MODW + modj * DM, u.pn, wr, wc, fr, fq);
+        if (PROBE_DUP && dry) return;
+        const bool lat = u.pm < PAN_LAT; const size_t prow = (size_t)(lat ? u.pm : u.pm - PAN_LAT) * 256;
+        const float* r = (lat ? res_lat : res_ctx) + prow * DM; float* o = (lat ? out_lat : out_ctx) + prow * DM;
+        const float* mv = mod + (size_t)(lat ? (u.pm >> 3) : 16) * MODW + modj * DM; const float* st = stats + (size_t)u.pm * 256 * 2;
+        if (lnres) epi_residual<true>(acc, r, o, mv, st, lg, lb, u.pn, wr, wc, fr, fq);
+        else epi_residual<false>(acc, r, o, mv, st, lg, lb, u.pn, wr, wc, fr, fq);
     }
 };
 struct GWo : GRes { static constexpr int NT = DM / 64; __device__ __forceinline__ bool next(int i, Unit& u) const { return nextu(i, u); } };
@@ -329,12 +346,13 @@
 
 struct GUp {
     static constexpr int NT = DM / 64; static constexpr bool PERM = true;
-    const bf16_t* H; const bf16_t* W; bf16_t* U; TwoPart tp; int lda, ldb;
+    const bf16_t* H; const bf16_t* W; bf16_t* U; TwoPart tp; int lda, ldb, dry;
     __device__ __forceinline__ bool next(int i, Unit& u) const { u.seg = 0; return tp.map(i * tp.G + tp.c, u); }
     __device__ __forceinline__ const char* a_ptr(const Unit& u) const { return (const char*)(H + (size_t)u.pm * 256 * DM); }
     __device__ __forceinline__ const char* b_ptr(const Unit& u) const { return (const char*)(W + (size_t)u.pn * 256 * DM); }
     __device__ __forceinline__ bool keep(const Unit&) const { return false; }
     __device__ __forceinline__ void epi(const f32x4 (&acc)[2][2][4][2], const Unit& u, int wr, int wc, int fr, int fq) const {
+        if (PROBE_DUP && dry) return;
         bf16_t* base = U + (size_t)((u.pm < PAN_LAT) ? (u.pm - tp.lat0) : (PAN_CH + u.pm - PAN_LAT)) * 256 * HID;
         const int row0 = wr * 64 + fr, col0 = u.pn * 256 + wc * 32 + 8 * fq;
 #pragma unroll
@@ -354,7 +372,7 @@
 constexpr float SCALE = ATT_SCALE, THR = 8.f, NEG = -1e30f;
 constexpr int SHM_V = 16384, SHM_K = 16384, OFF_WS = 65536, OFF_TAB = OFF_WS + 2048, LDS_ATTN = OFF_TAB + 15 * 512;
 static_assert(LDS_ATTN <= SCR_BYTES, "attention LDS");
-struct AUnit { const bf16_t* Q; const bf16_t* P0; const bf16_t* P1; int nfirst, NT, vofs; int r0, lo; const float* rpb; };
+struct AUnit { const bf16_t* Q; const bf16_t* P0; const bf16_t* P1; int nfirst, NT, vofs; int r0, lo; const float* rpb; int dry; };
 #define KSWZ(row, colB) ((row) * 256 + ((colB) ^ (((row) & 7) << 4)))
 #define SBAR() __builtin_amdgcn_sched_barrier(0)
 __device__ __forceinline__ int crow(int r, int hi) { return (r & 3) + 8 * (r >> 2) + 4 * hi; }
@@ -510,9 +528,10 @@
     for (int d0 = 0; d0 < 4; ++d0) { const unsigned w = cvt_pk_bf16(o[d0][r] * rli[r], 0.f); ost[orow * 128 + d0 * 32 + r32] = (bf16_t)(w & 0xffffu); } }
   asm volatile("s_waitcnt lgkmcnt(0)" ::: "memory");
   bf16_t* Ow = (bf16_t*)U.Q + (size_t)(wid * QBLK) * LDZ;
+  if (!(PROBE_DUP && U.dry)) {
 #pragma unroll
   for (int i = 0; i < 8; ++i) { const int id = i * 64 + lane, row = id >> 4, c16 = id & 15;
-    *(u32x4*)(Ow + (size_t)row * LDZ + c16 * 8) = *(const u32x4*)(ost + row * 128 + c16 * 8); }
+    *(u32x4*)(Ow + (size_t)row * LDZ + c16 * 8) = *(const u32x4*)(ost + row * 128 + c16 * 8); } }
   __syncthreads();
 #undef TILEP
 #undef SLOAD
@@ -549,35 +568,81 @@
     for (int j = 0; j < 8; ++j) { const f32x4 d = v[j] - mean; s2 += (d.x * d.x + d.y * d.y) + (d.z * d.z + d.w * d.w); }
     rstd = 1.0f / sqrtf(wave_sum(s2, lane) * (1.f / DM) + LN_EPS);
 }
+struct LnArgs { int nrows; const float* src_lat; const float* src_ctx; float* dst_lat; float* dst_ctx; bf16_t* H; float* stats; const float* g; const float* b; const float* modl; int shift_j, scale_j; };
+__device__ __forceinline__ void ln_load(const LnArgs& a, int m, f32x4 (&v)[8], int lane) {
+    const f32x4* sp = (const f32x4*)(m < NLAT ? a.src_lat + (size_t)m * DM : a.src_ctx + (size_t)(m - NLAT) * DM) + 2 * lane;
+#pragma unroll
+    for (int j = 0; j < 4; ++j) { v[2 * j] = sp[128 * j]; v[2 * j + 1] = sp[128 * j + 1]; }
+}
+struct LnVecs { f32x4 gg[8], bb[8], sc[8], sh[8]; };
 template <int MODE>
-__device__ __forceinline__ void ln_row(const float* src, float* dst, bf16_t* hrow, const float* g, const float* b, const float* shift, const float* scale, int lane) {
-    f32x4 v[8];
-#pragma unroll
-    for (int j = 0; j < 8; ++j) v[j] = ((const f32x4*)src)[lane + 64 * j];
+__device__ __forceinline__ void ln_process(const LnArgs& a, int m, f32x4 (&v)[8], const LnVecs& V, int lane) {
+    const bool lat = m < NLAT;
     float mean, rstd; row_stats(v, mean, rstd, lane);
     if (MODE >= 1) {
-#pragma unroll
-        for (int j = 0; j < 8; ++j) { const f32x4 gg = ((const f32x4*)g)[lane + 64 * j], bb = ((const f32x4*)b)[lane + 64 * j]; v[j] = (v[j] - mean) * rstd * gg + bb; ((f32x4*)dst)[lane + 64 * j] = v[j]; }
-        if (MODE == 2) return;
-        row_stats(v, mean, rstd, lane);
-    }
-#pragma unroll
-    for (int j = 0; j < 8; ++j) { const f32x4 sc = ((const f32x4*)scale)[lane + 64 * j], sh = ((const f32x4*)shift)[lane + 64 * j];
-        const f32x4 h = (v[j] - mean) * rstd * (sc + 1.0f) + sh; u32x2 w; w.x = cvt_pk_bf16(h.x, h.y); w.y = cvt_pk_bf16(h.z, h.w); ((u32x2*)hrow)[lane + 64 * j] = w; }
-}
-
-__device__ __forceinline__ void load16(const bf16_t* p, float (&v)[16]) {
-    const u32x4 a = *(const u32x4*)p, b = *(const u32x4*)(p + 8);
-    v[0] = bflo(a.x); v[1] = bfhi(a.x); v[2] = bflo(a.y); v[3] = bfhi(a.y); v[4] = bflo(a.z); v[5] = bfhi(a.z); v[6] = bflo(a.w); v[7] = bfhi(a.w);
-    v[8] = bflo(b.x); v[9] = bfhi(b.x); v[10] = bflo(b.y); v[11] = bfhi(b.y); v[12] = bflo(b.z); v[13] = bfhi(b.z); v[14] = bflo(b.w); v[15] = bfhi(b.w);
+        if (MODE == 1 && lane == 0) *(f32x2*)(a.stats + 2 * (size_t)m) = (f32x2){mean, rstd};
+        f32x4* dp = (f32x4*)(lat ? a.dst_lat + (size_t)m * DM : a.dst_ctx + (size_t)(m - NLAT) * DM) + 2 * lane;
+#pragma unroll
+        for (int j = 0; j < 4; ++j)
+#pragma unroll
+            for (int e = 0; e < 2; ++e) { v[2 * j + e] = (v[2 * j + e] - mean) * rstd * V.gg[2 * j + e] + V.bb[2 * j + e]; if (MODE == 2) dp[128 * j + e] = v[2 * j + e]; }
+        if (MODE == 1) row_stats(v, mean, rstd, lane);
+    }
+    if (MODE <= 1) {
+        u32x4* hp = (u32x4*)(a.H + (size_t)m * DM) + lane;
+#pragma unroll
+        for (int j = 0; j < 4; ++j) { const f32x4 h0 = (v[2 * j] - mean) * rstd * V.sc[2 * j] + V.sh[2 * j], h1 = (v[2 * j + 1] - mean) * rstd * V.sc[2 * j + 1] + V.sh[2 * j + 1];
+            u32x4 o; o.x = cvt_pk_bf16(h0.x, h0.y); o.y = cvt_pk_bf16(h0.z, h0.w); o.z = cvt_pk_bf16(h1.x, h1.y); o.w = cvt_pk_bf16(h1.z, h1.w); hp[64 * j] = o; }
+    }
+}
+__device__ __forceinline__ void ln_modvecs(const LnArgs& a, int bi, LnVecs& V, int lane) {
+    const float* md = a.modl + (size_t)bi * MODW; const f32x4* scp = (const f32x4*)(md + a.scale_j * DM) + 2 * lane; const f32x4* shp = (const f32x4*)(md + a.shift_j * DM) + 2 * lane;
+#pragma unroll
+    for (int j = 0; j < 4; ++j)
+#pragma unroll
+        for (int e = 0; e < 2; ++e) { V.sc[2 * j + e] = scp[128 * j + e] + 1.0f; V.sh[2 * j + e] = shp[128 * j + e]; }
+}
+template <int MODE>
+__device__ __forceinline__ void ln_phase(const LnArgs& a, int gw, int NGW, int lane) {
+    const int R = (a.nrows + NGW - 1) / NGW, mbeg = gw * R, mend = min(mbeg + R, a.nrows);
+    if (mbeg >= mend) return;
+    LnVecs V; int cur_bi = (mbeg < NLAT) ? (mbeg >> 11) : 16;
+    if (MODE >= 1) { const f32x4* gp = (const f32x4*)a.g + 2 * lane; const f32x4* bp = (const f32x4*)a.b + 2 * lane;
+#pragma unroll
+        for (int j = 0; j < 4; ++j)
+#pragma unroll
+            for (int e = 0; e < 2; ++e) { V.gg[2 * j + e] = gp[128 * j + e]; V.bb[2 * j + e] = bp[128 * j + e]; } }
+    if (MODE <= 1) ln_modvecs(a, cur_bi, V, lane);
+    f32x4 va[8], vb[8];
+    int m = mbeg;
+    ln_load(a, m, va, lane);
+#define LN_STEP(X, mm) do { if (MODE <= 1) { const int bi_ = ((mm) < NLAT) ? ((mm) >> 11) : 16; if (bi_ != cur_bi) { cur_bi = bi_; ln_modvecs(a, bi_, V, lane); } } ln_process<MODE>(a, (mm), X, V, lane); } while (0)
+    while (m < mend) {
+        if (m + 1 < mend) ln_load(a, m + 1, vb, lane);
+        asm volatile("" ::: "memory");
+        LN_STEP(va, m);
+        if (m + 1 >= mend) break;
+        if (m + 2 < mend) ln_load(a, m + 2, va, lane);
+        asm volatile("" ::: "memory");
+        LN_STEP(vb, m + 1);
+        m += 2;
+    }
+#undef LN_STEP
+}
+
+struct Raw16 { u32x4 a, b; };
+__device__ __forceinline__ Raw16 ldraw(const bf16_t* p) { Raw16 r; r.a = *(const u32x4*)p; r.b = *(const u32x4*)(p + 8); return r; }
+__device__ __forceinline__ void dec16(const Raw16& r, float (&v)[16]) {
+    v[0] = bflo(r.a.x); v[1] = bfhi(r.a.x); v[2] = bflo(r.a.y); v[3] = bfhi(r.a.y); v[4] = bflo(r.a.z); v[5] = bfhi(r.a.z); v[6] = bflo(r.a.w); v[7] = bfhi(r.a.w);
+    v[8] = bflo(r.b.x); v[9] = bfhi(r.b.x); v[10] = bflo(r.b.y); v[11] = bfhi(r.b.y); v[12] = bflo(r.b.z); v[13] = bfhi(r.b.z); v[14] = bflo(r.b.w); v[15] = bfhi(r.b.w);
 }
 __device__ __forceinline__ void store16(bf16_t* p, const float (&v)[16]) {
     u32x4 a, b; a.x = cvt_pk_bf16(v[0], v[1]); a.y = cvt_pk_bf16(v[2], v[3]); a.z = cvt_pk_bf16(v[4], v[5]); a.w = cvt_pk_bf16(v[6], v[7]);
     b.x = cvt_pk_bf16(v[8], v[9]); b.y = cvt_pk_bf16(v[10], v[11]); b.z = cvt_pk_bf16(v[12], v[13]); b.w = cvt_pk_bf16(v[14], v[15]);
     *(u32x4*)p = a; *(u32x4*)(p + 8) = b;
 }
-__device__ __forceinline__ void qk_norm_rope(bf16_t* p, const float* gain, const float* ropec, const float* ropes, int pos, int lane) {
-    float v[16]; load16(p, v);
+__device__ __forceinline__ void qk_norm_rope(const Raw16& raw, bf16_t* p, const float* gain, const float* ropec, const float* ropes, int pos, int lane, bool dry) {
+    float v[16]; dec16(raw, v);
     float ss = 0.f;
 #pragma unroll
     for (int j = 0; j < 16; ++j) ss += v[j] * v[j];
@@ -589,27 +654,36 @@
     if (pos >= 0) {
         const int ti = ((l8 & 4) ? 32 + (pos & 63) : (pos >> 6)) * 32 + 16 * (l8 & 1);
 #pragma unroll
-        for (int j = 0; j < 16; ++j) { const float pr = shfl_xor_l(v[j], 2, lane); const float c = ropec[ti + j], s = ropes[ti + j]; v[j] = v[j] * c + ((l8 & 2) ? pr : -pr) * s; }
-    }
-    store16(p, v);
-}
-__device__ __forceinline__ void prep_row(bf16_t* zr, int pos, int seqlen, bool rope, bool do_q, bool do_conv, const float* qg, const float* kg, const float* cw, const float* ropec, const float* ropes, int lane) {
-    if (do_q) qk_norm_rope(zr + QB0 + lane * 16, qg, ropec, ropes, rope ? pos : -1, lane);
-    if (lane < 16) qk_norm_rope(zr + KB0 + lane * 16, kg, ropec, ropes, rope ? pos : -1, lane);
+        for (int j = 0; j < 16; ++j) { const float pr = shfl_xor_l(v[j], 2, lane); const float c = ropec[ti + j], sn = ropes[ti + j]; v[j] = v[j] * c + ((l8 & 2) ? pr : -pr) * sn; }
+    }
+    if (!(PROBE_DUP && dry)) store16(p, v);
+}
+__device__ __forceinline__ void prep_row(bf16_t* zr, int pos, int seqlen, bool rope, bool do_q, bool do_conv, const float* qg, const float* kg, const float* cw, const float* ropec, const float* ropes, int lane, bool dry = false) {
+    const int ch = lane * 16; const bool hp = pos > 0, hn = pos < seqlen - 1;
+    Raw16 rq, rk, rb, rc, ru, rcp, rup, rcn, run;
+    rq = rk = rb = rc = ru = rcp = rup = rcn = run = Raw16{(u32x4){0u, 0u, 0u, 0u}, (u32x4){0u, 0u, 0u, 0u}};
+    if (do_q) rq = ldraw(zr + QB0 + ch);
+    if (lane < 16) rk = ldraw(zr + KB0 + ch);
+    if (do_conv) { rb = ldraw(zr + CB0 + ch); rc = ldraw(zr + CC0 + ch); ru = ldraw(zr + CX0 + ch);
+        if (hp) { rcp = ldraw(zr - INW + CC0 + ch); rup = ldraw(zr - INW + CX0 + ch); }
+        if (hn) { rcn = ldraw(zr + INW + CC0 + ch); run = ldraw(zr + INW + CX0 + ch); } }
+    asm volatile("" ::: "memory");
+    if (do_q) qk_norm_rope(rq, zr + QB0 + ch, qg, ropec, ropes, rope ? pos : -1, lane, dry);
+    if (lane < 16) qk_norm_rope(rk, zr + KB0 + ch, kg, ropec, ropes, rope ? pos : -1, lane, dry);
     if (do_conv) {
-        const int ch = lane * 16; float bg[16], c1[16], u1[16], accv[16];
-        load16(zr + CB0 + ch, bg); load16(zr + CC0 + ch, c1); load16(zr + CX0 + ch, u1);
+        float bg[16], c1[16], u1[16], accv[16];
+        dec16(rb, bg); dec16(rc, c1); dec16(ru, u1);
 #pragma unroll
         for (int j = 0; j < 16; ++j) accv[j] = cw[1024 + ch + j] * (c1[j] * u1[j]);
-        if (pos > 0) { load16(zr - INW + CC0 + ch, c1); load16(zr - INW + CX0 + ch, u1);
-#pragma unroll
-            for (int j = 0; j < 16; ++j) accv[j] += cw[ch + j] * (c1[j] * u1[j]); }
-        if (pos < seqlen - 1) { load16(zr + INW + CC0 + ch, c1); load16(zr + INW + CX0 + ch, u1);
-#pragma unroll
-            for (int j = 0; j < 16; ++j) accv[j] += cw[2048 + ch + j] * (c1[j] * u1[j]); }
+        dec16(rcp, c1); dec16(rup, u1);
+#pragma unroll
+        for (int j = 0; j < 16; ++j) accv[j] += cw[ch + j] * (c1[j] * u1[j]);
+        dec16(rcn, c1); dec16(run, u1);
+#pragma unroll
+        for (int j = 0; j < 16; ++j) accv[j] += cw[2048 + ch + j] * (c1[j] * u1[j]);
 #pragma unroll
         for (int j = 0; j < 16; ++j) accv[j] *= bg[j];
-        store16(zr + CB0 + ch, accv);
+        if (!(PROBE_DUP && dry)) store16(zr + CB0 + ch, accv);
     }
 }
 
@@ -636,9 +710,10 @@
     if (hi - lo > 1) bar = xcd_barrier_post((unsigned*)(args.ws + WS_CTL) + CW_BAR, (volatile LAS unsigned*)(ldsl + MISC_OFF + 32));
     int pid = 0;
 #define PHASE_BEGIN if (lo <= pid && pid < hi) { PHASE_CTX
-#define PHASE_END   if (pid + 1 < hi) xcd_barrier(bar, tid == 0); } ++pid;
+#define PHASE_END   if (pid + 1 < hi) { xcd_barrier(bar, tid == 0); if (PROBE_DUP & 16) xcd_barrier(bar, tid == 0); } } ++pid;
 
     PHASE_BEGIN
+    _Pragma("unroll 1") for (int rep = (PROBE_DUP & 4) ? 0 : 1; rep < 2; ++rep)
     {
         const float* c_in = ap->in[1]; const float* cctx_in = ap->in[3]; const float* w_mod = ap->in[4]; const float* b_mod = ap->in[5];
         float* MOD = WSP(float, WS_MOD); float* ROPEC = WSP(float, WS_ROPE); float* ROPES = ROPEC + 96 * 32;
@@ -684,18 +759,16 @@
             if (r < I_UP) { transpose_item(w_up + (size_t)l * DM * HID, HID, (bf16_t*)(wl + W_UP), DM, scr, r / (HID / 32), r % (HID / 32), lane); continue; } r -= I_UP;
             transpose_item(w_down + (size_t)l * HID * DM, DM, (bf16_t*)(wl + W_DN), HID, scr, r / (DM / 32), r % (DM / 32), lane);
         }
+        if (PROBE_DUP & 4) __syncthreads();
     }
     PHASE_END
 
     PHASE_BEGIN
     {
         const float* x_in = ap->in[0]; const float* ctx_in = ap->in[2]; const float* MOD = WSP(float, WS_MOD); bf16_t* H = WSP(bf16_t, WS_H);
-        for (int m = gw; m < MALL; m += NGW) {
-            const bool lat = m < NLAT; const int bi = lat ? (m >> 11) : 16;
-            const float* src = lat ? x_in + (size_t)m * DM : ctx_in + (size_t)(m - NLAT) * DM;
-            const float* md = MOD + (size_t)bi * MODW;
-            ln_row<0>(src, nullptr, H + (size_t)m * DM, nullptr, nullptr, md, md + DM, lane);
-        }
+        const LnArgs la{MALL, x_in, ctx_in, nullptr, nullptr, H, nullptr, nullptr, nullptr, MOD, 0, 1};
+        _Pragma("unroll 1") for (int rep = (PROBE_DUP & 8) ? 0 : 1; rep < 2; ++rep)
+        ln_phase<0>(la, gw, NGW, lane);
     }
     PHASE_END
 
@@ -707,7 +780,7 @@
             {
                 GInProj P; P.H = WSP(bf16_t, WS_H); P.W = (const bf16_t*)(ws + WS_W + (size_t)l * W_LAYER + W_IN); P.Z = WSP(bf16_t, WS_Z); P.ZC = WSP(bf16_t, WS_ZC); P.lda = DM; P.ldb = DM;
                 P.tp = TwoPart{ch * PAN_CH, INW / 256, ctx_here ? PAN_CTX : 0, with_ctx ? INW / 256 : (CB0 - KA0) / 256, with_ctx ? 0 : KA0 / 256, G, bx};
-                pg8::gemm_phase<GInProj>(ldsl, P, tid);
+                _Pragma("unroll 1") for (int rep = (PROBE_DUP & 1) ? 0 : 1; rep < 2; ++rep) { P.dry = (rep == 0); pg8::gemm_phase<GInProj>(ldsl, P, tid); }
             }
             PHASE_END
             PHASE_BEGIN
@@ -715,9 +788,10 @@
                 const float* qg = ap->in[8] + l * 128; const float* kg = ap->in[9] + l * 128; const float* cw = ap->in[10] + (size_t)l * 3 * 1024;
                 const float* ROPEC = WSP(float, WS_ROPE); const float* ROPES = ROPEC + 96 * 32; bf16_t* Z = WSP(bf16_t, WS_Z); bf16_t* ZC = WSP(bf16_t, WS_ZC);
                 const int nrows = CHROWS + (ctx_here ? NCTX : 0);
+                _Pragma("unroll 1") for (int rep = (PROBE_DUP & 32) ? 0 : 1; rep < 2; ++rep)
                 for (int m = gw; m < nrows; m += NGW) {
-                    if (m < CHROWS) prep_row(Z + (size_t)m * INW, m & 2047, SEQ, true, true, true, qg, kg, cw, ROPEC, ROPES, lane);
-                    else { const int mc = m - CHROWS; prep_row(ZC + (size_t)mc * INW, mc & 255, CTXL, false, with_ctx, with_ctx, qg, kg, cw, ROPEC, ROPES, lane); }
+                    if (m < CHROWS) prep_row(Z + (size_t)m * INW, m & 2047, SEQ, true, true, true, qg, kg, cw, ROPEC, ROPES, lane, rep == 0);
+                    else { const int mc = m - CHROWS; prep_row(ZC + (size_t)mc * INW, mc & 255, CTXL, false, with_ctx, with_ctx, qg, kg, cw, ROPEC, ROPES, lane, rep == 0); }
                 }
             }
             PHASE_END
@@ -725,8 +799,9 @@
             {
                 bf16_t* Z = WSP(bf16_t, WS_Z); bf16_t* ZC = WSP(bf16_t, WS_ZC); const float* rpb = ap->in[7];
                 const int n_dense = 512 + ((with_ctx && ctx_here) ? 256 : 0);
+                _Pragma("unroll 1") for (int rep = (PROBE_DUP & 2) ? 0 : 1; rep < 2; ++rep) {
                 for (int id = bx; id < n_dense; id += G) {
-                    att::AUnit A; A.r0 = 0; A.lo = 0; A.rpb = nullptr;
+                    att::AUnit A; A.r0 = 0; A.lo = 0; A.rpb = nullptr; A.dry = (rep == 0);
                     if (id < 512) {
                         const int bl = id >> 6, qh = (id >> 3) & 7, qb = id & 7, b = ch * 8 + bl;
                         A.Q = Z + ((size_t)(bl * SEQ + qb * 256) * INW + QB0 + qh * 128);
@@ -747,8 +822,9 @@
                     const int b = ch * 8 + bl; const bool edge = (r0 == 0 || r0 == 28); const int lo_ = (r0 == 0) ? 0 : (r0 == 28 ? 24 : r0 - 4);
                     att::AUnit A; A.Q = Z + ((size_t)(bl * SEQ + r0 * 64) * INW + QA0 + h * 128);
                     A.P0 = ZC + ((size_t)(b * CTXL) * INW + KA0 + h * 128); A.P1 = Z + ((size_t)(bl * SEQ + lo_ * 64) * INW + KA0 + h * 128);
-                    A.nfirst = 4; A.NT = 4 + (edge ? 8 : 12); A.vofs = VA0 - KA0; A.r0 = r0; A.lo = lo_; A.rpb = rpb + ((size_t)l * 8 + h) * 15 * 31;
+                    A.nfirst = 4; A.NT = 4 + (edge ? 8 : 12); A.vofs = VA0 - KA0; A.r0 = r0; A.lo = lo_; A.rpb = rpb + ((size_t)l * 8 + h) * 15 * 31; A.dry = (rep == 0);
                     att::attn_unit<true>(A, (char*)lds, tid);
+                }
                 }
             }
             PHASE_END
@@ -756,15 +832,16 @@
             {
                 GBranch P; P.Z = WSP(bf16_t, WS_Z); P.ZC = WSP(bf16_t, WS_ZC); P.W = (const bf16_t*)(ws + WS_W + (size_t)l * W_LAYER + W_BR); P.Hout = WSP(bf16_t, WS_H); P.lda = INW; P.ldb = 3072;
                 P.tp = TwoPart{ch * PAN_CH, DM / 256, (with_ctx && ctx_here) ? PAN_CTX : 0, DM / 256, 0, G, bx};
-                pg8::gemm_phase<GBranch>(ldsl, P, tid);
+                _Pragma("unroll 1") for (int rep = (PROBE_DUP & 1) ? 0 : 1; rep < 2; ++rep) { P.dry = (rep == 0); pg8::gemm_phase<GBranch>(ldsl, P, tid); }
             }
             PHASE_END
             PHASE_BEGIN
             {
                 GWo P; P.A_lat = WSP(bf16_t, WS_H); P.A_ctx = P.A_lat + (size_t)NLAT * DM; P.a_lat0 = 0; P.W = (const bf16_t*)(ws + WS_W + (size_t)l * W_LAYER + W_O); P.lda = DM; P.ldb = DM;
                 P.res_lat = (l == 0) ? ap->in[0] : (const float*)ap->out; P.res_ctx = ap->in[2]; P.out_lat = ap->out; P.out_ctx = WSP(float, WS_CTXS); P.mod = WSP(float, WS_MOD) + (size_t)l * 17 * MODW; P.modj = 2;
+                P.lnres = (l > 0); P.stats = WSP(float, WS_STATS); P.lg = ap->in[15] + (size_t)((l > 0 ? l - 1 : 0) * 2 + 1) * DM; P.lb = ap->in[16] + (size_t)((l > 0 ? l - 1 : 0) * 2 + 1) * DM;
                 P.tp = TwoPart{ch * PAN_CH, DM / 256, (with_ctx && ctx_here) ? PAN_CTX : 0, DM / 256, 0, G, bx};
-                pg8::gemm_phase<GWo>(ldsl, P, tid);
+                _Pragma("unroll 1") for (int rep = (PROBE_DUP & 1) ? 0 : 1; rep < 2; ++rep) { P.dry = (rep == 0); pg8::gemm_phase<GWo>(ldsl, P, tid); }
             }
             PHASE_END
         }
@@ -772,11 +849,8 @@
         {
             const int nrows = with_ctx ? MALL : NLAT; const float* g = ap->in[15] + (size_t)(l * 2 + 0) * DM; const float* bb = ap->in[16] + (size_t)(l * 2 + 0) * DM;
             float* OUT = ap->out; float* CTXS = WSP(float, WS_CTXS); bf16_t* H = WSP(bf16_t, WS_H); const float* MODL = WSP(float, WS_MOD) + (size_t)l * 17 * MODW;
-            for (int m = gw; m < nrows; m += NGW) {
-                const bool lat = m < NLAT; const int bi = lat ? (m >> 11) : 16;
-                float* row = lat ? OUT + (size_t)m * DM : CTXS + (size_t)(m - NLAT) * DM; const float* md = MODL + (size_t)bi * MODW;
-                ln_row<1>(row, row, H + (size_t)m * DM, g, bb, md + 3 * DM, md + 4 * DM, lane);
-            }
+            const LnArgs la{nrows, OUT, CTXS, OUT, CTXS, H, WSP(float, WS_STATS), g, bb, MODL, 3, 4};
+            ln_phase<1>(la, gw, NGW, lane);
         }
         PHASE_END
         for (int ch = 0; ch < 2; ++ch) {
@@ -785,15 +859,16 @@
             {
                 GUp P; P.H = WSP(bf16_t, WS_H); P.W = (const bf16_t*)(ws + WS_W + (size_t)l * W_LAYER + W_UP); P.U = WSP(bf16_t, WS_Z); P.lda = DM; P.ldb = DM;
                 P.tp = TwoPart{ch * PAN_CH, HID / 256, ctx_here ? PAN_CTX : 0, HID / 256, 0, G, bx};
-                pg8::gemm_phase<GUp>(ldsl, P, tid);
+                _Pragma("unroll 1") for (int rep = (PROBE_DUP & 1) ? 0 : 1; rep < 2; ++rep) { P.dry = (rep == 0); pg8::gemm_phase<GUp>(ldsl, P, tid); }
             }
             PHASE_END
             PHASE_BEGIN
             {
                 GDown P; P.A_lat = WSP(bf16_t, WS_Z); P.A_ctx = P.A_lat + (size_t)CHROWS * HID; P.a_lat0 = ch * PAN_CH; P.W = (const bf16_t*)(ws + WS_W + (size_t)l * W_LAYER + W_DN); P.lda = HID; P.ldb = HID;
                 P.res_lat = ap->out; P.res_ctx = WSP(float, WS_CTXS); P.out_lat = ap->out; P.out_ctx = WSP(float, WS_CTXS); P.mod = WSP(float, WS_MOD) + (size_t)l * 17 * MODW; P.modj = 5;
+                P.lnres = 1; P.stats = WSP(float, WS_STATS); P.lg = ap->in[15] + (size_t)(l * 2 + 0) * DM; P.lb = ap->in[16] + (size_t)(l * 2 + 0) * DM;
                 P.tp = TwoPart{ch * PAN_CH, DM / 256, ctx_here ? PAN_CTX : 0, DM / 256, 0, G, bx};
-                pg8::gemm_phase<GDown>(ldsl, P, tid);
+                _Pragma("unroll 1") for (int rep = (PROBE_DUP & 1) ? 0 : 1; rep < 2; ++rep) { P.dry = (rep == 0); pg8::gemm_phase<GDown>(ldsl, P, tid); }
             }
             PHASE_END
         }
@@ -801,12 +876,9 @@
         {
             const int nrows = with_ctx ? MALL : NLAT; const float* g = ap->in[15] + (size_t)(l * 2 + 1) * DM; const float* bb = ap->in[16] + (size_t)(l * 2 + 1) * DM;
             float* OUT = ap->out; float* CTXS = WSP(float, WS_CTXS); bf16_t* H = WSP(bf16_t, WS_H); const float* MODN = WSP(float, WS_MOD) + (size_t)(l + 1) * 17 * MODW;
-            for (int m = gw; m < nrows; m += NGW) {
-                const bool lat = m < NLAT; const int bi = lat ? (m >> 11) : 16;
-                float* row = lat ? OUT + (size_t)m * DM : CTXS + (size_t)(m - NLAT) * DM;
-                if (l + 1 < DEPTH) { const float* md = MODN + (size_t)bi * MODW; ln_row<1>(row, row, H + (size_t)m * DM, g, bb, md, md + DM, lane); }
-                else ln_row<2>(row, row, nullptr, g, bb, nullptr, nullptr, lane);
-            }
+            const LnArgs la{nrows, OUT, CTXS, OUT, CTXS, H, WSP(float, WS_STATS), g, bb, MODN, 0, 1};
+            if (l + 1 < DEPTH) ln_phase<1>(la, gw, NGW, lane);
+            else ln_phase<2>(la, gw, NGW, lane);
         }
         PHASE_END
     }
```

Result: faster. 11.09 ms (-3.2%).
